# Optimization experiments

Hardware: AMD Instinct MI355X
Metric: run time of the kernel (lower is better)

The kernel has to match this reference:

```python
"""Hybrid parallel-head-group diffusion / flow-matching backbone: one inference step, DEPTH layers.

Every layer: adaLN-modulated RMSNorm -> single combined input projection partitioned into four
head groups (A: 2-D neighbourhood attention, B: multi-head latent attention, C: GQA with qk-RMSNorm
and 2-D axial rotary, D: differential attention), each branch multiplied by its own SiLU gate path,
concatenated -> single output projection -> gated residual add. Final RMSNorm.
Context tokens are an un-noised prefix: modulated by c_ctx, they read only context tokens and carry
no position. Latent tokens read their latent keys plus all cached context keys in one softmax.

Inputs: x_prompt (BATCH, SEQ, D_MODEL); x_sample (DEC_BATCH, DEC_SEQ, D_MODEL);
  cache_* (DEC_BATCH, DEPTH, PAST_LEN, ...) per-layer context tensors; c (DEC_BATCH, D_MODEL).
Returns (y_prompt, y_sample, new_a_k, new_a_v, new_b_ckv, new_b_kpe, new_c_k, new_c_v, new_d_k, new_d_v):
  y_prompt  (BATCH, SEQ, D_MODEL)
  y_sample  (DEC_BATCH, DEC_SEQ, D_MODEL)
  new_a_k, new_a_v  (BATCH, DEPTH, SEQ, A_HEADS, HEAD_DIM)   neighbourhood-attention context keys/values
  new_b_ckv (BATCH, DEPTH, SEQ, B_KV_LORA)                    normalised compressed KV latent
  new_b_kpe (BATCH, DEPTH, SEQ, B_ROPE)                       decoupled rotary key (unrotated on context)
  new_c_k, new_c_v  (BATCH, DEPTH, SEQ, C_KV_HEADS, HEAD_DIM) GQA context keys (RMS-normalised)/values
  new_d_k   (BATCH, DEPTH, SEQ, D_HEADS, 2, D_QK)             differential-attention context keys (k1,k2)
  new_d_v   (BATCH, DEPTH, SEQ, D_HEADS, D_V)                 differential-attention context values
"""
import math
import jax, jax.numpy as jnp
from jax import lax
import numpy as np

D_MODEL = 4096
BATCH = 16
SEQ = 256
DEPTH = 2
DEC_BATCH = 4
DEC_SEQ = 2048
PAST_LEN = 256

GRID_W = 64
HEAD_DIM = 128
D_MIX = D_MODEL
GROUP_W = D_MIX // 4
A_HEADS = GROUP_W // HEAD_DIM
A_KH = 8
A_KW = 16
B_HEADS = GROUP_W // HEAD_DIM
B_NOPE = 128
B_ROPE = 64
B_V = 128
B_Q_LORA = 3 * D_MODEL // 16
B_KV_LORA = 512
C_HEADS = GROUP_W // HEAD_DIM
C_KV_HEADS = 2
D_HEADS = GROUP_W // HEAD_DIM
D_QK = HEAD_DIM // 2
D_V = HEAD_DIM
ROPE_THETA = 10000.0
Q_BLOCK = 128
EPS = 1e-6
IN_SIZES = (A_HEADS * HEAD_DIM, A_HEADS * HEAD_DIM, A_HEADS * HEAD_DIM, GROUP_W,
            B_Q_LORA, B_KV_LORA, B_ROPE, GROUP_W,
            C_HEADS * HEAD_DIM, C_KV_HEADS * HEAD_DIM, C_KV_HEADS * HEAD_DIM, GROUP_W,
            D_HEADS * 2 * D_QK, D_HEADS * 2 * D_QK, D_HEADS * D_V, GROUP_W)
IN_COLS = sum(IN_SIZES)


def rmsnorm(x, g):
    xf = x.astype(jnp.float32)
    y = xf * lax.rsqrt(jnp.mean(xf * xf, axis=-1, keepdims=True) + EPS)
    return (y * g.astype(jnp.float32)).astype(x.dtype)


def rope_1d(x, pos):
    d = x.shape[-1]
    half = d // 2
    freqs = ROPE_THETA ** (-(jnp.arange(half, dtype=jnp.float32) * 2.0 / d))
    ang = pos.astype(jnp.float32)[:, None] * freqs[None, :]
    shape = (1, x.shape[1]) + (1,) * (x.ndim - 3) + (half,)
    cos = jnp.cos(ang).reshape(shape)
    sin = jnp.sin(ang).reshape(shape)
    xf = x.astype(jnp.float32)
    x1, x2 = xf[..., :half], xf[..., half:]
    return jnp.concatenate([x1 * cos - x2 * sin, x2 * cos + x1 * sin], axis=-1).astype(x.dtype)


def axial_rope(x):
    t = jnp.arange(x.shape[1])
    h = x.shape[-1] // 2
    return jnp.concatenate([rope_1d(x[..., :h], t // GRID_W), rope_1d(x[..., h:], t % GRID_W)], axis=-1)


def block_attn(q, k, v, scale):
    B, T, G, R, Dk = q.shape
    nb = T // Q_BLOCK
    qb = jnp.moveaxis(q.reshape(B, nb, Q_BLOCK, G, R, Dk), 1, 0)

    def one(qi):
        s = jnp.einsum('bqgrd,bsgd->bgrqs', qi, k, preferred_element_type=jnp.float32) * scale
        p = jax.nn.softmax(s, axis=-1)
        return jnp.einsum('bgrqs,bsge->bqgre', p.astype(v.dtype), v)

    o = lax.map(one, qb)
    return jnp.moveaxis(o, 0, 1).reshape(B, T, G, R, v.shape[-1])


def natten_attn(q, k, v, k_ctx, v_ctx, rpb):
    B, T, H, Dh = q.shape
    rows = T // GRID_W
    kh = min(A_KH, rows)
    r = jnp.arange(rows)
    start_r = jnp.clip(r - kh // 2, 0, rows - kh)
    row_idx = start_r[:, None] + jnp.arange(kh)[None, :]
    col = jnp.arange(GRID_W)
    start_c = jnp.clip(col - A_KW // 2, 0, GRID_W - A_KW)
    col_ok = (col[None, :] >= start_c[:, None]) & (col[None, :] < start_c[:, None] + A_KW)
    dr_idx = row_idx - r[:, None] + (A_KH - 1)
    dc_idx = jnp.clip(col[None, :] - col[:, None], -(A_KW - 1), A_KW - 1) + (A_KW - 1)
    bias = rpb.astype(jnp.float32)[:, dr_idx[:, None, :, None], dc_idx[None, :, None, :]]
    scale = Dh ** -0.5
    qg = q.reshape(B, rows, GRID_W, H, Dh)
    kg = k.reshape(B, rows, GRID_W, H, Dh)[:, row_idx]
    vg = v.reshape(B, rows, GRID_W, H, Dh)[:, row_idx]
    s_loc = jnp.einsum('brqhd,brkwhd->bhrqkw', qg, kg, preferred_element_type=jnp.float32) * scale
    s_loc = jnp.where(col_ok[None, None, None, :, None, :], s_loc + bias[None], -jnp.inf)
    s_ctx = jnp.einsum('brqhd,bshd->bhrqs', qg, k_ctx, preferred_element_type=jnp.float32) * scale
    nloc = kh * GRID_W
    s = jnp.concatenate([s_loc.reshape(B, H, rows, GRID_W, nloc), s_ctx], axis=-1)
    p = jax.nn.softmax(s, axis=-1).astype(v.dtype)
    p_loc = p[..., :nloc].reshape(B, H, rows, GRID_W, kh, GRID_W)
    p_ctx = p[..., nloc:]
    o = jnp.einsum('bhrqkw,brkwhd->brqhd', p_loc, vg) + jnp.einsum('bhrqs,bshd->brqhd', p_ctx, v_ctx)
    return o.reshape(B, T, H * Dh)


def mla_expand(ckv, kpe, w_ukv):
    B, S, _ = ckv.shape
    kv = jnp.einsum('bsc,ce->bse', ckv, w_ukv).reshape(B, S, B_HEADS, B_NOPE + B_V)
    k_nope, v = kv[..., :B_NOPE], kv[..., B_NOPE:]
    k_pe = jnp.broadcast_to(kpe[:, :, None, :], (B, S, B_HEADS, B_ROPE))
    return jnp.concatenate([k_nope, k_pe], axis=-1), v


def mla_attn(q, k, v):
    B, T = q.shape[:2]
    return block_attn(q[:, :, :, None], k, v, (B_NOPE + B_ROPE) ** -0.5).reshape(B, T, B_HEADS * B_V)


def gqa_attn(q, k, v):
    B, T = q.shape[:2]
    qg = q.reshape(B, T, C_KV_HEADS, C_HEADS // C_KV_HEADS, HEAD_DIM)
    return block_attn(qg, k, v, HEAD_DIM ** -0.5).reshape(B, T, C_HEADS * HEAD_DIM)


def diff_attn(q, k, v, lp, lam_init):
    B, T = q.shape[:2]
    S = k.shape[1]
    o = block_attn(q.reshape(B, T, D_HEADS * 2, 1, D_QK), k.reshape(B, S, D_HEADS * 2, D_QK),
                   jnp.repeat(v, 2, axis=2), D_QK ** -0.5)
    o = o.reshape(B, T, D_HEADS, 2, D_V).astype(jnp.float32)
    f32 = jnp.float32
    lam = (jnp.exp(jnp.sum(lp['d_lq1'].astype(f32) * lp['d_lk1'].astype(f32)))
           - jnp.exp(jnp.sum(lp['d_lq2'].astype(f32) * lp['d_lk2'].astype(f32))) + lam_init)
    od = o[..., 0, :] - lam * o[..., 1, :]
    od = rmsnorm(od, lp['d_subln']) * (1.0 - lam_init)
    return od.reshape(B, T, D_HEADS * D_V).astype(q.dtype)


def project(h, lp):
    B, T, _ = h.shape
    z = jnp.einsum('btd,de->bte', h, lp['w_in'])
    offsets = np.cumsum(IN_SIZES)[:-1].tolist()
    (a_q, a_k, a_v, a_z, b_cq, b_ckv, b_kpe, b_z,
     c_q, c_k, c_v, c_z, d_q, d_k, d_v, d_z) = jnp.split(z, offsets, axis=-1)
    b_q = jnp.einsum('btc,ce->bte', rmsnorm(b_cq, lp['b_q_norm']), lp['b_w_uq'])
    qs = (a_q.reshape(B, T, A_HEADS, HEAD_DIM),
          b_q.reshape(B, T, B_HEADS, B_NOPE + B_ROPE),
          rmsnorm(c_q.reshape(B, T, C_HEADS, HEAD_DIM), lp['c_q_norm']),
          d_q.reshape(B, T, D_HEADS, 2, D_QK))
    kvs = (a_k.reshape(B, T, A_HEADS, HEAD_DIM), a_v.reshape(B, T, A_HEADS, HEAD_DIM),
           rmsnorm(b_ckv, lp['b_kv_norm']), b_kpe,
           rmsnorm(c_k.reshape(B, T, C_KV_HEADS, HEAD_DIM), lp['c_k_norm']),
           c_v.reshape(B, T, C_KV_HEADS, HEAD_DIM),
           d_k.reshape(B, T, D_HEADS, 2, D_QK), d_v.reshape(B, T, D_HEADS, D_V))
    gates = (a_z, b_z, c_z, d_z)
    return qs, kvs, gates


def merge(outs, gates, w_out):
    y = jnp.concatenate([o * jax.nn.silu(z) for o, z in zip(outs, gates)], axis=-1)
    return jnp.einsum('bte,ed->btd', y, w_out)


def mix_context(h, lp, lam_init):
    B, T = h.shape[:2]
    qs, kvs, gates = project(h, lp)
    q_a, q_b, q_c, q_d = qs
    a_k, a_v, b_ckv, b_kpe, c_k, c_v, d_k, d_v = kvs
    o_a = block_attn(q_a[:, :, :, None], a_k, a_v, HEAD_DIM ** -0.5).reshape(B, T, A_HEADS * HEAD_DIM)
    k_b, v_b = mla_expand(b_ckv, b_kpe, lp['b_w_ukv'])
    o_b = mla_attn(q_b, k_b, v_b)
    o_c = gqa_attn(q_c, c_k, c_v)
    o_d = diff_attn(q_d, d_k, d_v, lp, lam_init)
    return merge((o_a, o_b, o_c, o_d), gates, lp['w_out']), kvs


def mix_latent(h, lp, ctx, lam_init):
    qs, kvs, gates = project(h, lp)
    q_a, q_b, q_c, q_d = qs
    a_k, a_v, b_ckv, b_kpe, c_k, c_v, d_k, d_v = kvs
    ca_k, ca_v, cb_ckv, cb_kpe, cc_k, cc_v, cd_k, cd_v = ctx
    o_a = natten_attn(q_a, a_k, a_v, ca_k, ca_v, lp['a_rpb'])
    q_b = jnp.concatenate([q_b[..., :B_NOPE], axial_rope(q_b[..., B_NOPE:])], axis=-1)
    k_bl, v_bl = mla_expand(b_ckv, axial_rope(b_kpe), lp['b_w_ukv'])
    k_bc, v_bc = mla_expand(cb_ckv, cb_kpe, lp['b_w_ukv'])
    o_b = mla_attn(q_b, jnp.concatenate([k_bl, k_bc], axis=1), jnp.concatenate([v_bl, v_bc], axis=1))
    o_c = gqa_attn(axial_rope(q_c), jnp.concatenate([axial_rope(c_k), cc_k], axis=1),
                   jnp.concatenate([c_v, cc_v], axis=1))
    o_d = diff_attn(axial_rope(q_d), jnp.concatenate([axial_rope(d_k), cd_k], axis=1),
                    jnp.concatenate([d_v, cd_v], axis=1), lp, lam_init)
    return merge((o_a, o_b, o_c, o_d), gates, lp['w_out'])


def modulate(x, g, mod):
    shift, scale, gate = jnp.split(mod, 3, axis=-1)
    return rmsnorm(x, g) * (1.0 + scale) + shift, gate


def setup_inputs(seed: int = 0) -> dict:
    key = jax.random.key(seed)
    ks = jax.random.split(key, 32)
    f32 = jnp.float32

    def nrm(k, shape, s=1.0):
        return jax.random.normal(k, shape, f32) * s

    def gain(k, shape):
        return 1.0 + 0.02 * jax.random.normal(k, shape, f32)

    return {
        'x_prompt': nrm(ks[0], (BATCH, SEQ, D_MODEL)),
        'x_sample': nrm(ks[1], (DEC_BATCH, DEC_SEQ, D_MODEL)),
        'cache_a_k': nrm(ks[2], (DEC_BATCH, DEPTH, PAST_LEN, A_HEADS, HEAD_DIM)),
        'cache_a_v': nrm(ks[3], (DEC_BATCH, DEPTH, PAST_LEN, A_HEADS, HEAD_DIM)),
        'cache_b_ckv': nrm(ks[4], (DEC_BATCH, DEPTH, PAST_LEN, B_KV_LORA)),
        'cache_b_kpe': nrm(ks[5], (DEC_BATCH, DEPTH, PAST_LEN, B_ROPE)),
        'cache_c_k': nrm(ks[6], (DEC_BATCH, DEPTH, PAST_LEN, C_KV_HEADS, HEAD_DIM)),
        'cache_c_v': nrm(ks[7], (DEC_BATCH, DEPTH, PAST_LEN, C_KV_HEADS, HEAD_DIM)),
        'cache_d_k': nrm(ks[8], (DEC_BATCH, DEPTH, PAST_LEN, D_HEADS, 2, D_QK)),
        'cache_d_v': nrm(ks[9], (DEC_BATCH, DEPTH, PAST_LEN, D_HEADS, D_V)),
        'c': nrm(ks[10], (DEC_BATCH, D_MODEL)),
        'c_ctx': nrm(ks[11], (D_MODEL,)),
        'norm_g': gain(ks[12], (DEPTH, D_MODEL)),
        'w_ada': nrm(ks[13], (DEPTH, D_MODEL, 3 * D_MODEL), 0.5 * D_MODEL ** -0.5),
        'b_ada': nrm(ks[14], (DEPTH, 3 * D_MODEL), 0.02),
        'w_in': nrm(ks[15], (DEPTH, D_MODEL, IN_COLS), D_MODEL ** -0.5),
        'w_out': nrm(ks[16], (DEPTH, D_MIX, D_MODEL), D_MIX ** -0.5),
        'a_rpb': nrm(ks[17], (DEPTH, A_HEADS, 2 * A_KH - 1, 2 * A_KW - 1), 0.1),
        'b_q_norm': gain(ks[18], (DEPTH, B_Q_LORA)),
        'b_w_uq': nrm(ks[19], (DEPTH, B_Q_LORA, B_HEADS * (B_NOPE + B_ROPE)), B_Q_LORA ** -0.5),
        'b_kv_norm': gain(ks[20], (DEPTH, B_KV_LORA)),
        'b_w_ukv': nrm(ks[21], (DEPTH, B_KV_LORA, B_HEADS * (B_NOPE + B_V)), B_KV_LORA ** -0.5),
        'c_q_norm': gain(ks[22], (DEPTH, HEAD_DIM)),
        'c_k_norm': gain(ks[23], (DEPTH, HEAD_DIM)),
        'd_lq1': nrm(ks[24], (DEPTH, D_QK), 0.1),
        'd_lk1': nrm(ks[25], (DEPTH, D_QK), 0.1),
        'd_lq2': nrm(ks[26], (DEPTH, D_QK), 0.1),
        'd_lk2': nrm(ks[27], (DEPTH, D_QK), 0.1),
        'd_subln': gain(ks[28], (DEPTH, D_V)),
        'final_norm_g': gain(ks[29], (D_MODEL,)),
    }


def reference(x_prompt, x_sample, cache_a_k, cache_a_v, cache_b_ckv, cache_b_kpe, cache_c_k, cache_c_v,
              cache_d_k, cache_d_v, c, c_ctx, norm_g, w_ada, b_ada, w_in, w_out, a_rpb, b_q_norm, b_w_uq,
              b_kv_norm, b_w_ukv, c_q_norm, c_k_norm, d_lq1, d_lk1, d_lq2, d_lk2, d_subln, final_norm_g):
    def layer_params(l):
        return dict(w_in=w_in[l], w_out=w_out[l], a_rpb=a_rpb[l], b_q_norm=b_q_norm[l], b_w_uq=b_w_uq[l],
                    b_kv_norm=b_kv_norm[l], b_w_ukv=b_w_ukv[l], c_q_norm=c_q_norm[l], c_k_norm=c_k_norm[l],
                    d_lq1=d_lq1[l], d_lk1=d_lk1[l], d_lq2=d_lq2[l], d_lk2=d_lk2[l], d_subln=d_subln[l])

    xp = x_prompt
    ctx_tensors = []
    silu_ctx = jax.nn.silu(c_ctx)
    for l in range(DEPTH):
        lp = layer_params(l)
        lam_init = 0.8 - 0.6 * math.exp(-0.3 * l)
        mod = jnp.einsum('d,de->e', silu_ctx, w_ada[l]) + b_ada[l]
        h, gate = modulate(xp, norm_g[l], mod)
        out, kvs = mix_context(h, lp, lam_init)
        xp = xp + gate * out
        ctx_tensors.append(kvs)
    y_prompt = rmsnorm(xp, final_norm_g)

    def stack_state(i):
        return jnp.stack([t[i] for t in ctx_tensors], axis=1)

    new_a_k = stack_state(0)
    new_a_v = stack_state(1)
    new_b_ckv = stack_state(2)
    new_b_kpe = stack_state(3)
    new_c_k = stack_state(4)
    new_c_v = stack_state(5)
    new_d_k = stack_state(6)
    new_d_v = stack_state(7)

    xs = x_sample
    silu_c = jax.nn.silu(c)
    for l in range(DEPTH):
        lp = layer_params(l)
        lam_init = 0.8 - 0.6 * math.exp(-0.3 * l)
        mod = (jnp.einsum('bd,de->be', silu_c, w_ada[l]) + b_ada[l])[:, None, :]
        h, gate = modulate(xs, norm_g[l], mod)
        ctx = (cache_a_k[:, l], cache_a_v[:, l], cache_b_ckv[:, l], cache_b_kpe[:, l],
               cache_c_k[:, l], cache_c_v[:, l], cache_d_k[:, l], cache_d_v[:, l])
        xs = xs + gate * mix_latent(h, lp, ctx, lam_init)
    y_sample = rmsnorm(xs, final_norm_g)

    return (y_prompt, y_sample, new_a_k, new_a_v, new_b_ckv, new_b_kpe, new_c_k, new_c_v, new_d_k, new_d_v)
```

## Files before the change

### kernel.hip

```cpp
#include <hip/hip_runtime.h>
#include <cstdio>
#include <cstdint>

#ifndef MK_MODE
#define MK_MODE 0
#endif
#ifndef NAIVE_ATTN
#define NAIVE_ATTN 0
#endif

#define LAS __attribute__((address_space(3)))
typedef unsigned short bf16_t;
typedef short bf16x8 __attribute__((ext_vector_type(8)));
typedef short s16x4 __attribute__((ext_vector_type(4)));
typedef float f32x4 __attribute__((ext_vector_type(4)));
typedef float f32x2 __attribute__((ext_vector_type(2)));
typedef float f32x16 __attribute__((ext_vector_type(16)));
typedef unsigned u32x4 __attribute__((ext_vector_type(4)));
typedef unsigned u32x2 __attribute__((ext_vector_type(2)));

constexpr int DM = 4096, NPB = 16, PSEQ = 256, NLB = 4, LSEQ = 2048, PAST = 256, DEPTH = 2;
constexpr int NP = NPB * PSEQ, NL = NLB * LSEQ, NTOK = NP + NL;
constexpr int LKV = LSEQ + PAST, NKV = NP + NLB * LKV;
constexpr int INC = 13120, LDZ = 13312;
constexpr float EPS = 1e-6f;
constexpr int ZC_AQ = 0, ZC_AK = 1024, ZC_AV = 2048, ZC_AZ = 3072, ZC_BCQ = 4096, ZC_BCKV = 4864, ZC_BZ = 5376, ZC_CQ = 6400, ZC_CK = 7424, ZC_CV = 7680,
              ZC_CZ = 7936, ZC_DQ = 8960, ZC_DK = 9984, ZC_DV = 11008, ZC_DZ = 12032, ZC_BKPE = 13056;
constexpr int LDQB = 1536, LDKVB = 2048, LDO = 5120;
constexpr size_t O_YP = 0, O_YS = 16777216, O_AK = 50331648, O_AV = 58720256, O_BCKV = 67108864, O_BKPE = 71303168, O_CK = 71827456, O_CV = 73924608,
                 O_DK = 76021760, O_DV = 84410368, O_END = 92798976;
constexpr size_t MiB = 1u << 20;
constexpr size_t WS_CTL = 0, CTL_BYTES = 1 * MiB;
constexpr int CW_BAR = 4096;
constexpr int CW_Q = 8192;
constexpr size_t CTL_MOD = 65536;
constexpr size_t WS_TAB = 1 * MiB;
constexpr size_t WS_BT1 = 2 * MiB, BT1_L = (size_t)LDZ * DM * 2;
constexpr size_t WS_BT2 = WS_BT1 + 2 * BT1_L, BT2_L = (size_t)DM * DM * 2;
constexpr size_t WS_BUQ = WS_BT2 + 2 * BT2_L, BUQ_L = (size_t)1536 * 768 * 2;
constexpr size_t WS_BUKV = WS_BUQ + 2 * BUQ_L, BUKV_L = (size_t)2048 * 512 * 2;
constexpr size_t WS_H = WS_BUKV + 2 * BUKV_L;
constexpr size_t WS_Z = WS_H + (size_t)NTOK * DM * 2;
constexpr size_t WS_QB = WS_Z + (size_t)NKV * LDZ * 2;
constexpr size_t WS_KVB = WS_QB + (size_t)NKV * LDQB * 2;
constexpr size_t WS_OB = WS_KVB + (size_t)NKV * LDKVB * 2;
constexpr size_t WS_Y = WS_OB + (size_t)NTOK * LDO * 2;
constexpr size_t WS_X = WS_Y + (size_t)NTOK * DM * 2;
constexpr size_t WS_END = WS_X + (size_t)NTOK * DM * 4;
static_assert(WS_BT1 % 256 == 0 && WS_BT2 % 256 == 0 && WS_BUQ % 256 == 0 && WS_BUKV % 256 == 0 && WS_H % 256 == 0 && WS_Z % 256 == 0 && WS_QB % 256 == 0 && WS_KVB % 256 == 0 &&
              WS_OB % 256 == 0 && WS_Y % 256 == 0 && WS_X % 256 == 0, "ws alignment");
constexpr int TB_C64 = 0, TB_S64 = 1024, TB_C128 = 2048, TB_S128 = 4096, TB_LAM = 6144;
constexpr int RING_BYTES = 131072, MISC_OFF = RING_BYTES + 320, LDS_BYTES = 147456;
constexpr int NWAVES = 8, NTHR = 512;

#define LDS_WAIT() asm volatile("s_waitcnt lgkmcnt(0)" ::: "memory")
#define VM_WAIT() asm volatile("s_waitcnt vmcnt(0)" ::: "memory")
__device__ __forceinline__ unsigned f2bf(float f) { unsigned u = __builtin_bit_cast(unsigned, f); return (u + 0x7fffu + ((u >> 16) & 1u)) >> 16; }
__device__ __forceinline__ unsigned pk2(float lo, float hi) { return f2bf(lo) | (f2bf(hi) << 16); }
__device__ __forceinline__ float bf2f(unsigned short b) { return __builtin_bit_cast(float, ((unsigned)b) << 16); }
__device__ __forceinline__ float bflo(unsigned w) { return __builtin_bit_cast(float, w << 16); }
__device__ __forceinline__ float bfhi(unsigned w) { return __builtin_bit_cast(float, w & 0xffff0000u); }
__device__ __forceinline__ unsigned cvt_pk_bf16(float lo, float hi) { unsigned r; asm volatile("v_cvt_pk_bf16_f32 %0, %1, %2" : "=v"(r) : "v"(lo), "v"(hi)); return r; }
template <int M> __device__ __forceinline__ float shx(float x) {
    if constexpr (M < 32) return __builtin_bit_cast(float, __builtin_amdgcn_ds_swizzle(__builtin_bit_cast(int, x), (M << 10) | 0x1f));
    else { auto rr = __builtin_amdgcn_permlane32_swap(__builtin_bit_cast(unsigned, x), __builtin_bit_cast(unsigned, x), false, false);
           return __builtin_bit_cast(float, (unsigned)rr[0]) == x ? __builtin_bit_cast(float, (unsigned)rr[1]) : __builtin_bit_cast(float, (unsigned)rr[0]); }
}
__device__ __forceinline__ float wave_sum(float v) {
    v += shx<1>(v); v += shx<2>(v); v += shx<4>(v); v += shx<8>(v); v += shx<16>(v);
    auto rr = __builtin_amdgcn_permlane32_swap(__builtin_bit_cast(unsigned, v), __builtin_bit_cast(unsigned, v), false, false);
    return __builtin_bit_cast(float, (unsigned)rr[0]) + __builtin_bit_cast(float, (unsigned)rr[1]);
}
__device__ __forceinline__ float wave_max(float v) {
    v = fmaxf(v, shx<1>(v)); v = fmaxf(v, shx<2>(v)); v = fmaxf(v, shx<4>(v)); v = fmaxf(v, shx<8>(v)); v = fmaxf(v, shx<16>(v));
    auto rr = __builtin_amdgcn_permlane32_swap(__builtin_bit_cast(unsigned, v), __builtin_bit_cast(unsigned, v), false, false);
    return fmaxf(__builtin_bit_cast(float, (unsigned)rr[0]), __builtin_bit_cast(float, (unsigned)rr[1]));
}
__device__ __forceinline__ float silu_f(float x) { return x / (1.0f + __expf(-x)); }
__device__ __forceinline__ int kvrow_of_tok(int tok) { if (tok < NP) return tok; const int r = tok - NP; return NP + (r >> 11) * LKV + (r & 2047); }

namespace pg8 {
constexpr int BM = 256, BK = 64, HALF = 128, HTB = HALF * BK * 2, STAGE_BYTES = 8 * HTB, NXCD = 8, WGM = 8;
__host__ __device__ __forceinline__ int lds_byte(int r, int c) { const int st = (r >> 4) * 2 + (c >> 5), rr = r & 15, cc = c & 31, ob = rr * 64 + cc * 2; return st * 1024 + (ob ^ (((ob >> 9) & 1) << 5)); }
__host__ __device__ __forceinline__ void stage_rc(int b, int& R, int& C) { const int st = b / 1024, sb = b % 1024, swz = sb ^ (((sb >> 9) & 1) << 5); R = (st >> 1) * 16 + swz / 64; C = (st & 1) * 32 + (swz % 64) / 2; }
__host__ __device__ __forceinline__ int perm32(int rho) { const int n = rho >> 4, i = rho & 15; return 8 * (i >> 2) + 4 * n + (i & 3); }

struct Unit { int pm, pn; };
struct Gemm { const bf16_t* A; const bf16_t* Bt; int M, N, K, lda, ldb; };

struct StaticOrder {
    int nM, nN, nwg, G, c;
    __host__ __device__ void init(int M, int N, int G_, int c_) { nM = M / BM; nN = N / BM; nwg = nM * nN; G = G_; c = c_; }
    __host__ __device__ bool next(int i, Unit& u) const {
        const long L = (long)i * G + c; if (L >= nwg) return false;
        int wgid = (int)L; { const int q = nwg / NXCD, r = nwg % NXCD, xcd = wgid % NXCD, off = wgid / NXCD; wgid = (xcd < r ? xcd * (q + 1) : r * (q + 1) + (xcd - r) * q) + off; }
        const int nig = WGM * nN, gid = wgid / nig, fm = gid * WGM, gsz = (nM - fm) < WGM ? (nM - fm) : WGM;
        u.pm = fm + ((wgid % nig) % gsz); u.pn = (wgid % nig) / gsz; return true;
    }
    __device__ __forceinline__ void a_ready(const Unit&) const {}
    __device__ __forceinline__ void done(const Unit&) const {}
};

struct EpiBf16 {
    static constexpr bool PERM = true;
    bf16_t* O; int ldc; int remap;
    __device__ __forceinline__ void operator()(const f32x4 (&acc)[2][2][4][2], const Unit& u, int wr, int wc, int fr, int fq) const {
        int pmo = u.pm; if (remap && pmo >= 16) { const int j = pmo - 16; pmo = 16 + (j >> 3) * 9 + (j & 7); }
        const int row0 = pmo * BM + wr * 64 + fr, col0 = u.pn * BM + wc * 32 + 8 * fq;
#pragma unroll
        for (int ai = 0; ai < 2; ++ai)
#pragma unroll
            for (int m = 0; m < 4; ++m) { bf16_t* rowp = O + (size_t)(row0 + ai * HALF + m * 16) * ldc + col0;
#pragma unroll
                for (int bj = 0; bj < 2; ++bj) { const f32x4 v0 = acc[ai][bj][m][0], v1 = acc[ai][bj][m][1];
                    u32x4 w; w.x = cvt_pk_bf16(v0[0], v0[1]); w.y = cvt_pk_bf16(v0[2], v0[3]); w.z = cvt_pk_bf16(v1[0], v1[1]); w.w = cvt_pk_bf16(v1[2], v1[3]);
                    *(u32x4*)(rowp + bj * HALF) = w; } }
    }
};
struct EpiRes {
    static constexpr bool PERM = false;
    const float* xinP; const float* xinL; float* xout; const float* gate;
    __device__ __forceinline__ void operator()(const f32x4 (&acc)[2][2][4][2], const Unit& u, int wr, int wc, int fr, int fq) const {
        const int row0 = u.pm * BM + wr * 64 + fr, col0 = u.pn * BM + wc * 32 + 4 * fq;
        const int v = u.pm < 16 ? 0 : 1 + ((u.pm - 16) >> 3);
        const float* gv = gate + (size_t)v * 12288 + col0;
        const float* xb = u.pm < 16 ? xinP + (size_t)row0 * DM : xinL + (size_t)(row0 - NP) * DM;
        f32x4 g4[2][2];
#pragma unroll
        for (int bj = 0; bj < 2; ++bj)
#pragma unroll
            for (int n = 0; n < 2; ++n) g4[bj][n] = *(const f32x4*)(gv + bj * HALF + n * 16);
#pragma unroll
        for (int ai = 0; ai < 2; ++ai)
#pragma unroll
            for (int m = 0; m < 4; ++m) { const size_t ro = (size_t)(ai * HALF + m * 16) * DM + col0; float* op = xout + (size_t)row0 * DM + ro; const float* ip = xb + ro;
#pragma unroll
                for (int bj = 0; bj < 2; ++bj)
#pragma unroll
                    for (int n = 0; n < 2; ++n) { const f32x4 x4 = *(const f32x4*)(ip + bj * HALF + n * 16); *(f32x4*)(op + bj * HALF + n * 16) = x4 + g4[bj][n] * acc[ai][bj][m][n]; } }
    }
};

template <class Epi, class Sched>
__device__ __forceinline__ void gemm_phase(LAS unsigned char* lds, const Gemm g, const Sched& S, const Epi& E) {
    int tid_ = threadIdx.x; asm volatile("" : "+v"(tid_));
    const int tid = tid_, wid = __builtin_amdgcn_readfirstlane(tid >> 6), lane = tid & 63, wr = wid >> 2, wc = wid & 3, fr = lane & 15, fq = lane >> 4;
    const int K = g.K, nt = K / BK;
    unsigned voffA[2], voffB[2];
#pragma unroll
    for (int i = 0; i < 2; ++i) { int R, C; stage_rc(tid * 16 + i * 8192, R, C); const int Rb = Epi::PERM ? ((R & ~31) + perm32(R & 31)) : R;
        voffA[i] = (unsigned)(R * g.lda + C) * 2u; voffB[i] = (unsigned)(Rb * g.ldb + C) * 2u; }
    const size_t kstep = (size_t)(BK * 2);
    const size_t hstepA = (size_t)HALF * g.lda * 2, hstepB = (size_t)HALF * g.ldb * 2;
    const size_t tstepA = 2 * hstepA, tstepB = 2 * hstepB;
    const unsigned ldsw = (unsigned)wid * 1024u;
    const int aoff = lds_byte(wr * 64 + fr, fq * 8), boff = lds_byte(wc * 32 + fr, fq * 8);
#define PG8_SA(b, h) (((b) * 2 + (h)) * HTB)
#define PG8_SB(b, h) ((4 + (b) * 2 + (h)) * HTB)
#define PG8_STAGE(bufoff, gbase, voff) do { _Pragma("unroll") for (int _i = 0; _i < 2; ++_i) \
        __builtin_amdgcn_global_load_lds((const unsigned*)((const char*)(gbase) + (voff)[_i]), (LAS unsigned*)(lds + (bufoff) + ldsw + _i * 8192), 16, 0, 0); } while (0)
#define PG8_LDA(dst, b, h) do { _Pragma("unroll") for (int m = 0; m < 4; ++m) _Pragma("unroll") for (int k = 0; k < 2; ++k) dst[m][k] = *(const LAS bf16x8*)(lds + PG8_SA(b, h) + aoff + m * 2048 + k * 1024); } while (0)
#define PG8_LDB(dst, b, h) do { _Pragma("unroll") for (int n = 0; n < 2; ++n) _Pragma("unroll") for (int k = 0; k < 2; ++k) dst[n][k] = *(const LAS bf16x8*)(lds + PG8_SB(b, h) + boff + n * 2048 + k * 1024); } while (0)
#define PG8_MMA(ai, bj, At, Bt) do { __builtin_amdgcn_s_setprio(1); _Pragma("unroll") for (int m = 0; m < 4; ++m) _Pragma("unroll") for (int n = 0; n < 2; ++n) _Pragma("unroll") for (int k = 0; k < 2; ++k) \
        acc[ai][bj][m][n] = __builtin_amdgcn_mfma_f32_16x16x32_bf16(Bt[n][k], At[m][k], acc[ai][bj][m][n], 0, 0, 0); __builtin_amdgcn_s_setprio(0); } while (0)
#define PG8_WAIT_V(n) asm volatile("s_waitcnt vmcnt(" #n ")" ::: "memory")
#define PG8_WAIT_L(n) asm volatile("s_waitcnt lgkmcnt(" #n ")" ::: "memory")
#define PG8_BAR __builtin_amdgcn_s_barrier()
#define PG8_SCHED __builtin_amdgcn_sched_barrier(0)
    Unit cur, nxt; int ui = 0;
    if (!S.next(0, cur)) return;
    f32x4 acc[2][2][4][2];
#pragma unroll
    for (int a = 0; a < 2; ++a)
#pragma unroll
        for (int b = 0; b < 2; ++b)
#pragma unroll
            for (int m = 0; m < 4; ++m)
#pragma unroll
                for (int n = 0; n < 2; ++n) acc[a][b][m][n] = (f32x4){0.f, 0.f, 0.f, 0.f};
    bf16x8 At[4][2], B0[2][2], B1[2][2];
    const char* cA = (const char*)g.A + (size_t)cur.pm * tstepA; const char* cB = (const char*)g.Bt + (size_t)cur.pn * tstepB;
    S.a_ready(cur);
    PG8_STAGE(PG8_SB(0, 0), cB, voffB); PG8_STAGE(PG8_SA(0, 0), cA, voffA); PG8_STAGE(PG8_SB(0, 1), cB + hstepB, voffB); PG8_STAGE(PG8_SA(0, 1), cA + hstepA, voffA);
    if (wr == 1) PG8_BAR;
    PG8_WAIT_V(4); PG8_BAR;
    PG8_STAGE(PG8_SB(1, 0), cB + kstep, voffB); PG8_STAGE(PG8_SA(1, 0), cA + kstep, voffA); PG8_STAGE(PG8_SB(1, 1), cB + hstepB + kstep, voffB);
    PG8_WAIT_V(6); PG8_BAR;
    for (;;) {
        const bool has_next = S.next(ui + 1, nxt);
        const char* nA = has_next ? (const char*)g.A + (size_t)nxt.pm * tstepA : cA; const char* nB = has_next ? (const char*)g.Bt + (size_t)nxt.pn * tstepB : cB;
        for (int t = 0; t < nt; t += 2) {
            const bool last = (t == nt - 2);
            const char* a1 = cA + (size_t)(t + 1) * kstep;
            const char* a2 = last ? nA : cA + (size_t)(t + 2) * kstep; const char* b2 = last ? nB : cB + (size_t)(t + 2) * kstep;
            const char* a3 = a2 + kstep; const char* b3 = b2 + kstep;
            if (last && has_next) S.a_ready(nxt);
            PG8_LDB(B0, 0, 0); PG8_SCHED; PG8_LDA(At, 0, 0); PG8_STAGE(PG8_SA(1, 1), a1 + hstepA, voffA);
            PG8_WAIT_L(8); PG8_BAR; PG8_WAIT_L(0); PG8_MMA(0, 0, At, B0); PG8_BAR; PG8_SCHED;
            PG8_LDB(B1, 0, 1); PG8_STAGE(PG8_SB(0, 0), b2, voffB);
            PG8_BAR; PG8_WAIT_L(0); PG8_MMA(0, 1, At, B1); PG8_BAR;
            PG8_LDA(At, 0, 1); PG8_STAGE(PG8_SA(0, 0), a2, voffA);
            PG8_BAR; PG8_WAIT_L(0); PG8_MMA(1, 0, At, B0); PG8_BAR; PG8_SCHED;
            PG8_STAGE(PG8_SB(0, 1), b2 + hstepB, voffB);
            PG8_WAIT_V(6); PG8_BAR; PG8_MMA(1, 1, At, B1); PG8_BAR;
            PG8_LDB(B0, 1, 0); PG8_SCHED; PG8_LDA(At, 1, 0); PG8_STAGE(PG8_SA(0, 1), a2 + hstepA, voffA);
            PG8_WAIT_L(8); PG8_BAR; PG8_WAIT_L(0); PG8_MMA(0, 0, At, B0); PG8_BAR; PG8_SCHED;
            PG8_LDB(B1, 1, 1); PG8_STAGE(PG8_SB(1, 0), b3, voffB);
            PG8_BAR; PG8_WAIT_L(0); PG8_MMA(0, 1, At, B1); PG8_BAR;
            PG8_LDA(At, 1, 1); PG8_STAGE(PG8_SA(1, 0), a3, voffA);
            PG8_BAR; PG8_WAIT_L(0); PG8_MMA(1, 0, At, B0); PG8_BAR; PG8_SCHED;
            PG8_STAGE(PG8_SB(1, 1), b3 + hstepB, voffB);
            PG8_WAIT_V(6); PG8_BAR; PG8_MMA(1, 1, At, B1); PG8_BAR;
        }
        E(acc, cur, wr, wc, fr, fq); S.done(cur);
        if (!has_next) break;
#pragma unroll
        for (int a = 0; a < 2; ++a)
#pragma unroll
            for (int b = 0; b < 2; ++b)
#pragma unroll
                for (int m = 0; m < 4; ++m)
#pragma unroll
                    for (int n = 0; n < 2; ++n) acc[a][b][m][n] = (f32x4){0.f, 0.f, 0.f, 0.f};
        cur = nxt; cA = nA; cB = nB; ++ui;
    }
    PG8_WAIT_V(0);
    if (wr == 0) PG8_BAR;
    PG8_BAR;
#undef PG8_SA
#undef PG8_SB
#undef PG8_STAGE
#undef PG8_LDA
#undef PG8_LDB
#undef PG8_MMA
#undef PG8_WAIT_V
#undef PG8_WAIT_L
#undef PG8_BAR
#undef PG8_SCHED
}
}

struct AttnUnit {
    const bf16_t* Q; int ldq;
    const bf16_t* K; int ldk;
    const bf16_t* Kpe;
    const bf16_t* V; int ldv;
    bf16_t* O;
    int nkeys;
    int nt, ntreal, nfirst, base1, base2;
    float scale;
    int masked;
    int tq0;
    const float* rpb;
};

__host__ __device__ __forceinline__ int attn_nunits(int sect, int rnd) {
    if (rnd == 0) return sect == 2 ? 512 : 256;
    return sect == 0 ? 128 : sect == 1 ? 256 : sect == 2 ? 256 : 0;
}
__device__ __forceinline__ AttnUnit make_unit(int sect, int rnd, int idx, int l, bf16_t* z, bf16_t* qb, bf16_t* kvb, bf16_t* ob, const float* a_rpb) {
    AttnUnit U; U.Kpe = nullptr; U.masked = 0; U.tq0 = 0; U.rpb = nullptr;
    int tok0, kq0, kk0, h, grp;
    if (rnd == 0) {
        const int qblk = idx & 7; int lb;
        if (sect == 2) { h = (idx >> 3) & 15; lb = idx >> 7; } else { h = (idx >> 3) & 7; lb = idx >> 6; }
        tok0 = NP + lb * LSEQ + qblk * 256; kk0 = NP + lb * LKV; kq0 = kk0 + qblk * 256; U.nkeys = LKV;
        grp = sect == 0 ? 1 : sect == 1 ? 2 : sect == 2 ? 3 : 0;
        if (sect == 3) { U.masked = 1; U.tq0 = qblk * 256; U.rpb = a_rpb + (size_t)(l * 8 + h) * 465; }
    } else {
        int pb;
        if (sect == 2) { h = idx & 15; pb = idx >> 4; grp = 3; }
        else if (sect == 0) { h = idx & 7; pb = idx >> 3; grp = 1; }
        else { const int i2 = idx & 127; h = i2 & 7; pb = i2 >> 3; grp = idx < 128 ? 2 : 0; }
        tok0 = pb * 256; kk0 = tok0; kq0 = tok0; U.nkeys = PSEQ;
    }
    const bf16_t* zq = z + (size_t)kq0 * LDZ; const bf16_t* zk = z + (size_t)kk0 * LDZ;
    if (grp == 0) { U.Q = zq + ZC_AQ + h * 128; U.ldq = LDZ; U.K = zk + ZC_AK + h * 128; U.ldk = LDZ; U.V = zk + ZC_AV + h * 128; U.ldv = LDZ; U.scale = 0.08838834764831845f; U.O = ob + (size_t)tok0 * LDO + h * 128; }
    else if (grp == 1) { U.Q = qb + (size_t)kq0 * LDQB + h * 192; U.ldq = LDQB; U.K = kvb + (size_t)kk0 * LDKVB + h * 256; U.ldk = LDKVB; U.Kpe = zk + ZC_BKPE; U.V = kvb + (size_t)kk0 * LDKVB + h * 256 + 128; U.ldv = LDKVB;
        U.scale = 0.07216878364870323f; U.O = ob + (size_t)tok0 * LDO + 1024 + h * 128; }
    else if (grp == 2) { U.Q = zq + ZC_CQ + h * 128; U.ldq = LDZ; U.K = zk + ZC_CK + (h >> 2) * 128; U.ldk = LDZ; U.V = zk + ZC_CV + (h >> 2) * 128; U.ldv = LDZ; U.scale = 0.08838834764831845f; U.O = ob + (size_t)tok0 * LDO + 2048 + h * 128; }
    else { U.Q = zq + ZC_DQ + h * 64; U.ldq = LDZ; U.K = zk + ZC_DK + h * 64; U.ldk = LDZ; U.V = zk + ZC_DV + (h >> 1) * 128; U.ldv = LDZ; U.scale = 0.125f; U.O = ob + (size_t)tok0 * LDO + 3072 + h * 128; }
    if (U.masked) {
        const int r0 = U.tq0 >> 6; int lo = r0 - 4; lo = lo < 0 ? 0 : (lo > 24 ? 24 : lo); int hs = r0 + 3 - 4; hs = hs < 0 ? 0 : (hs > 24 ? 24 : hs); const int hiR = hs + 7;
        U.ntreal = 4 + (hiR - lo + 1); U.nt = (U.ntreal + 1) & ~1; U.nfirst = 4; U.base1 = 32; U.base2 = lo;
    } else { U.nt = U.nkeys / 64; U.ntreal = U.nt; U.nfirst = U.nt; U.base1 = 0; U.base2 = 0; }
    return U;
}

__device__ __forceinline__ void naive_unit(const AttnUnit& U, int DK, LAS float* sc_all, LAS float* q_all) {
    const int wid = threadIdx.x >> 6, lane = threadIdx.x & 63;
    LAS float* sc = sc_all + wid * 2304; LAS float* qf = q_all + wid * 192;
    const int nkeys = U.nkeys;
    for (int rr = 0; rr < 32; ++rr) {
        const int row = wid * 32 + rr;
        const bf16_t* qp = U.Q + (size_t)row * U.ldq;
        for (int d = lane; d < DK; d += 64) qf[d] = bf2f(qp[d]);
        LDS_WAIT(); asm volatile("" ::: "memory");
        float mx = -3e38f;
        const int t = U.tq0 + row, qr = t >> 6, qc = t & 63;
        int srw = qr - 4; srw = srw < 0 ? 0 : (srw > 24 ? 24 : srw); int scw = qc - 8; scw = scw < 0 ? 0 : (scw > 48 ? 48 : scw);
        for (int k0 = 0; k0 < nkeys; k0 += 64) {
            const int k = k0 + lane; const bf16_t* kp = U.K + (size_t)k * U.ldk; float dot = 0.f;
            const int d1 = DK < 128 ? DK : 128;
            for (int d = 0; d < d1; d += 8) { const u32x4 w = *(const u32x4*)(kp + d);
                dot += bflo(w.x) * qf[d] + bfhi(w.x) * qf[d + 1] + bflo(w.y) * qf[d + 2] + bfhi(w.y) * qf[d + 3] + bflo(w.z) * qf[d + 4] + bfhi(w.z) * qf[d + 5] + bflo(w.w) * qf[d + 6] + bfhi(w.w) * qf[d + 7]; }
            if (DK == 192) { const bf16_t* kp2 = U.Kpe + (size_t)k * LDZ;
                for (int d = 0; d < 64; d += 8) { const u32x4 w = *(const u32x4*)(kp2 + d); const int e = 128 + d;
                    dot += bflo(w.x) * qf[e] + bfhi(w.x) * qf[e + 1] + bflo(w.y) * qf[e + 2] + bfhi(w.y) * qf[e + 3] + bflo(w.z) * qf[e + 4] + bfhi(w.z) * qf[e + 5] + bflo(w.w) * qf[e + 6] + bfhi(w.w) * qf[e + 7]; } }
            float s = dot * U.scale;
            if (U.masked && k < LSEQ) { const int kr = k >> 6, kc = k & 63;
                const bool ok = kr >= srw && kr < srw + 8 && kc >= scw && kc < scw + 16;
                int dc = kc - qc; dc = dc < -15 ? -15 : (dc > 15 ? 15 : dc); dc += 15; const int dr = kr - qr + 7;
                const float b = U.rpb[ok ? dr * 31 + dc : 0];
                s = ok ? s + b : -3e38f; }
            sc[k] = s; mx = fmaxf(mx, s);
        }
        mx = wave_max(mx);
        LDS_WAIT(); asm volatile("" ::: "memory");
        float sum = 0.f;
        for (int k = lane; k < nkeys; k += 64) { const float s = sc[k]; const float p = s > -1e37f ? __expf(s - mx) : 0.f; sc[k] = p; sum += p; }
        sum = wave_sum(sum);
        LDS_WAIT(); asm volatile("" ::: "memory");
        const float inv = 1.0f / sum;
        float a0 = 0.f, a1 = 0.f;
        for (int k = 0; k < nkeys; ++k) { const float p = sc[k]; const bf16_t* vp = U.V + (size_t)k * U.ldv; a0 += p * bf2f(vp[lane]); a1 += p * bf2f(vp[64 + lane]); }
        bf16_t* op = U.O + (size_t)row * LDO; op[lane] = (bf16_t)f2bf(a0 * inv); op[64 + lane] = (bf16_t)f2bf(a1 * inv);
        LDS_WAIT(); asm volatile("" ::: "memory");
    }
}

namespace att {
constexpr float THR = 8.f;
#define SBAR() __builtin_amdgcn_sched_barrier(0)
__device__ __forceinline__ int crow(int r, int hi) { return (r & 3) + 8 * (r >> 2) + 4 * hi; }
__device__ __forceinline__ void partialSM(f32x16& p0, f32x16& p1, float& m_reg, float& mn, float& alpha, float C, float thr_raw) {
    float pmax = p0[0];
#pragma unroll
    for (int r = 1; r < 16; ++r) pmax = fmaxf(pmax, p0[r]);
#pragma unroll
    for (int r = 0; r < 16; ++r) pmax = fmaxf(pmax, p1[r]);
    { auto rr = __builtin_amdgcn_permlane32_swap(__float_as_uint(pmax), __float_as_uint(pmax), false, false);
      pmax = fmaxf(__uint_as_float(rr[0]), __uint_as_float(rr[1])); }
    if (__builtin_expect(__all(pmax - m_reg <= thr_raw), 1)) { mn = m_reg; alpha = 1.f; }
    else { mn = fmaxf(m_reg, pmax); alpha = __builtin_amdgcn_exp2f((m_reg - mn) * C); m_reg = mn; }
    const float mnC = -mn * C;
#pragma unroll
    for (int r = 0; r < 16; ++r) p0[r] = fmaf(p0[r], C, mnC);
#pragma unroll
    for (int r = 0; r < 16; ++r) p1[r] = fmaf(p1[r], C, mnC);
#pragma unroll
    for (int r = 0; r < 16; ++r) p0[r] = __builtin_amdgcn_exp2f(p0[r]);
}
__device__ __forceinline__ void finishSM(f32x16& p0, f32x16& p1, float alpha, float& l_reg, bf16x8& pa0, bf16x8& pa1, bf16x8& pa2, bf16x8& pa3) {
#pragma unroll
    for (int r = 0; r < 16; ++r) p1[r] = __builtin_amdgcn_exp2f(p1[r]);
    float ps = 0;
#pragma unroll
    for (int r = 0; r < 16; ++r) ps += p0[r];
#pragma unroll
    for (int r = 0; r < 16; ++r) ps += p1[r];
    { auto rr = __builtin_amdgcn_permlane32_swap(__float_as_uint(ps), __float_as_uint(ps), false, false);
      ps = __uint_as_float(rr[0]) + __uint_as_float(rr[1]); }
    l_reg = l_reg * alpha + ps;
#define PK4(P, BASE, OUT) do { unsigned a0 = cvt_pk_bf16(P[BASE + 0], P[BASE + 1]), a1 = cvt_pk_bf16(P[BASE + 2], P[BASE + 3]);   \
    unsigned b0 = cvt_pk_bf16(P[BASE + 4], P[BASE + 5]), b1 = cvt_pk_bf16(P[BASE + 6], P[BASE + 7]);                              \
    auto r0 = __builtin_amdgcn_permlane32_swap(a0, b0, false, false); auto r1 = __builtin_amdgcn_permlane32_swap(a1, b1, false, false); \
    u32x4 w = {r0[0], r1[0], r0[1], r1[1]}; OUT = *reinterpret_cast<bf16x8*>(&w); } while (0)
    PK4(p0, 0, pa0); PK4(p0, 8, pa1); PK4(p1, 0, pa2); PK4(p1, 8, pa3);
#undef PK4
}
template <int DK> __device__ __forceinline__ int kswz(int row, int colB) { return row * (DK * 2) + (colB ^ ((row & 7) << 4)); }
template <int DK> __device__ __forceinline__ void qkt(f32x16& p0, f32x16& p1, const char* Ks, const bf16x8* qr, const char* qlds, int r32, int hi) {
    p0 = f32x16{}; p1 = f32x16{};
#pragma unroll
    for (int d0 = 0; d0 < DK / 16; ++d0) { const int cb = (d0 * 16 + hi * 8) * 2;
        const bf16x8 b0 = *reinterpret_cast<const bf16x8*>(Ks + kswz<DK>(r32, cb));
        const bf16x8 b1 = *reinterpret_cast<const bf16x8*>(Ks + kswz<DK>(32 + r32, cb));
        bf16x8 q; if (d0 < 8) q = qr[d0]; else q = *reinterpret_cast<const bf16x8*>(qlds + (d0 - 8) * 8192);
        p0 = __builtin_amdgcn_mfma_f32_32x32x16_bf16(b0, q, p0, 0, 0, 0);
        p1 = __builtin_amdgcn_mfma_f32_32x32x16_bf16(b1, q, p1, 0, 0, 0); }
}
__device__ __forceinline__ int v_st(int k, int c) { const int kk = (k & ~0xC) | ((k & 4) << 1) | ((k & 8) >> 1); return ((kk >> 3) * 4 + (c >> 5)) * 512 + ((kk & 7) * 32 + (c & 31)) * 2; }
__device__ __forceinline__ int v_rd_base(int lane) { return ((lane & 3) << 3) | (((lane >> 2) & 3) << 6) | (((lane >> 4) & 1) << 5) | (((lane >> 5) & 1) << 8); }
constexpr int v_rd_off(int d0, int ks, int half) { return d0 * 512 + ks * 4096 + half * 2048; }
template <int OFF> __device__ __forceinline__ s16x4 tr_read(int vb) {
    s16x4 r; asm volatile("ds_read_b64_tr_b16 %0, %1 offset:%2" : "=&v"(r) : "v"(vb), "i"(OFF) : "memory"); return r;
}
template <int D0> __device__ __forceinline__ void pv_one(f32x16& od, int vb, bf16x8 pa0, bf16x8 pa1, bf16x8 pa2, bf16x8 pa3) {
    const s16x4 l0 = tr_read<v_rd_off(D0, 0, 0)>(vb), h0 = tr_read<v_rd_off(D0, 0, 1)>(vb), l1 = tr_read<v_rd_off(D0, 1, 0)>(vb), h1 = tr_read<v_rd_off(D0, 1, 1)>(vb);
    const s16x4 l2 = tr_read<v_rd_off(D0, 2, 0)>(vb), h2 = tr_read<v_rd_off(D0, 2, 1)>(vb), l3 = tr_read<v_rd_off(D0, 3, 0)>(vb), h3 = tr_read<v_rd_off(D0, 3, 1)>(vb);
    asm volatile("s_waitcnt lgkmcnt(0)" ::: "memory"); SBAR();
#define PK(L, H) (bf16x8){L[0], L[1], L[2], L[3], H[0], H[1], H[2], H[3]}
    od = __builtin_amdgcn_mfma_f32_32x32x16_bf16(pa0, PK(l0, h0), od, 0, 0, 0);
    od = __builtin_amdgcn_mfma_f32_32x32x16_bf16(pa1, PK(l1, h1), od, 0, 0, 0);
    od = __builtin_amdgcn_mfma_f32_32x32x16_bf16(pa2, PK(l2, h2), od, 0, 0, 0);
    od = __builtin_amdgcn_mfma_f32_32x32x16_bf16(pa3, PK(l3, h3), od, 0, 0, 0);
#undef PK
}
__device__ __forceinline__ void pv_d0(f32x16* o, int vb, bf16x8 pa0, bf16x8 pa1, bf16x8 pa2, bf16x8 pa3) {
    pv_one<0>(o[0], vb, pa0, pa1, pa2, pa3); pv_one<1>(o[1], vb, pa0, pa1, pa2, pa3); pv_one<2>(o[2], vb, pa0, pa1, pa2, pa3); pv_one<3>(o[3], vb, pa0, pa1, pa2, pa3);
}

template <int DK, bool MASK>
__device__ __forceinline__ void attn_body(const AttnUnit& U, char* lds) {
    constexpr int SHM_V = 16384, SHM_K = 64 * DK * 2, ND0 = DK / 16, NKC = DK / 64, CPR = DK / 8, SD = 1;
    int tid_ = threadIdx.x; asm volatile("" : "+v"(tid_));
    const int tid = tid_, wid = __builtin_amdgcn_readfirstlane(tid >> 6), lane = tid & 63, r32 = lane & 31, hi = lane >> 5;
    char* V_lds = lds; char* K_lds = lds + 2 * SHM_V;
    float* wsf = (float*)(lds + 2 * SHM_V + 2 * SHM_K) + wid * 64; float* li_l = wsf; float* al_l = wsf + 32;
    float* rpb_l = (float*)(lds + 2 * SHM_V + 2 * SHM_K + 2048);
    const float Cc = U.scale * 1.4426950408889634f, thr_raw = THR / U.scale;
    constexpr int NQR = ND0 < 8 ? ND0 : 8;
    const char* qlds = lds + 2 * SHM_V + 2 * SHM_K + 4096 + tid * 16;
    float m_reg = -1e30f, l_reg = 0; f32x16 o[4] = {}; bf16x8 qr[NQR];
    { const bf16_t* Qw = U.Q + (long)(wid * 32 + r32) * U.ldq + hi * 8;
#pragma unroll
      for (int d0 = 0; d0 < NQR; ++d0) qr[d0] = *reinterpret_cast<const bf16x8*>(Qw + d0 * 16);
#pragma unroll
      for (int d0 = 8; d0 < ND0; ++d0) *(bf16x8*)(lds + 2 * SHM_V + 2 * SHM_K + 4096 + tid * 16 + (d0 - 8) * 8192) = *reinterpret_cast<const bf16x8*>(Qw + d0 * 16); }
    int qrw = 0, srw = 0, qc = 0; unsigned vm0 = 0, vm1 = 0;
    if constexpr (MASK) {
        qrw = (U.tq0 >> 6) + (wid >> 1); srw = qrw - 4; srw = srw < 0 ? 0 : (srw > 24 ? 24 : srw);
        qc = 32 * (wid & 1) + r32; int scq = qc - 8; scq = scq < 0 ? 0 : (scq > 48 ? 48 : scq);
#pragma unroll
        for (int r = 0; r < 16; ++r) { const int k0 = crow(r, hi), k1 = 32 + k0; vm0 |= (unsigned)(k0 >= scq && k0 < scq + 16) << r; vm1 |= (unsigned)(k1 >= scq && k1 < scq + 16) << r; }
        const float isc = 1.0f / U.scale;
        if (tid < 465) rpb_l[tid] = U.rpb[tid] * isc;
    }
    const int sr = tid >> 4, sc = (tid & 15) * 8, vst0 = v_st(sr, sc), vst1 = v_st(32 + sr, sc);
    const int vo0 = sr * U.ldv + sc, vo1 = (32 + sr) * U.ldv + sc, vts = 64 * U.ldv;
    int ko[NKC], kst[NKC]; bool kpe[NKC];
#pragma unroll
    for (int i = 0; i < NKC; ++i) { const int c = tid + i * 512, row = c / CPR, cc = c % CPR;
        kpe[i] = (DK == 192 && cc >= 16);
        ko[i] = kpe[i] ? row * LDZ + (cc - 16) * 8 : row * U.ldk + cc * 8;
        kst[i] = kswz<DK>(row, cc * 16); }
    const int ktsn = 64 * U.ldk, ktsp = 64 * LDZ;
    const int vb0 = (int)(uintptr_t)V_lds + v_rd_base(lane);
    struct Slot { bf16x8 vs0, vs1, ks[NKC]; } sl[SD];
#define KT_OF(j) ((j) < U.nfirst ? U.base1 + (j) : U.base2 + (j) - U.nfirst)
#define SLOAD(i, j) do { const int kt_ = KT_OF(j); sl[i].vs0 = *reinterpret_cast<const bf16x8*>(U.V + (vo0 + kt_ * vts)); sl[i].vs1 = *reinterpret_cast<const bf16x8*>(U.V + (vo1 + kt_ * vts)); \
    _Pragma("unroll") for (int c_ = 0; c_ < NKC; ++c_) sl[i].ks[c_] = kpe[c_] ? *reinterpret_cast<const bf16x8*>(U.Kpe + (ko[c_] + kt_ * ktsp)) : *reinterpret_cast<const bf16x8*>(U.K + (ko[c_] + kt_ * ktsn)); } while (0)
#define SWRITE(b, i) do { *(bf16x8*)(V_lds + (b) * SHM_V + vst0) = sl[i].vs0; *(bf16x8*)(V_lds + (b) * SHM_V + vst1) = sl[i].vs1; \
    _Pragma("unroll") for (int c_ = 0; c_ < NKC; ++c_) *(bf16x8*)(K_lds + (b) * SHM_K + kst[c_]) = sl[i].ks[c_]; } while (0)
#define SWAIT() do { if constexpr (SD == 1) asm volatile("s_waitcnt vmcnt(0)" ::: "memory"); else if constexpr (NKC == 1) asm volatile("s_waitcnt vmcnt(3)" ::: "memory"); else asm volatile("s_waitcnt vmcnt(4)" ::: "memory"); } while (0)
#define RESC(a) do { if (__any((a) < 1.f)) { if (hi == 0) al_l[r32] = (a); asm volatile("s_waitcnt lgkmcnt(0)" ::: "memory"); \
    _Pragma("unroll") for (int d = 0; d < 4; ++d) _Pragma("unroll") for (int r = 0; r < 16; ++r) o[d][r] *= al_l[crow(r, hi)]; } } while (0)
#define MASKB(P0, P1, j) do { if constexpr (MASK) { const int kt_ = KT_OF(j); \
    if ((j) >= U.ntreal || (kt_ < 32 && (kt_ < srw || kt_ > srw + 7))) { _Pragma("unroll") for (int r = 0; r < 16; ++r) { P0[r] = -1e30f; P1[r] = -1e30f; } } \
    else if (kt_ < 32) { const int bi_ = (kt_ - qrw + 7) * 31 + 15 - qc; \
        _Pragma("unroll") for (int r = 0; r < 16; ++r) { const int kc_ = crow(r, hi); const bool v0_ = (vm0 >> r) & 1u, v1_ = (vm1 >> r) & 1u; \
            const float b0_ = rpb_l[v0_ ? bi_ + kc_ : 0], b1_ = rpb_l[v1_ ? bi_ + kc_ + 32 : 0]; \
            P0[r] = v0_ ? P0[r] + b0_ : -1e30f; P1[r] = v1_ ? P1[r] + b1_ : -1e30f; } } } } while (0)
    f32x16 pA0, pA1, pB0, pB1; float mnA, mnB, alA, alB; bf16x8 pa0, pa1, pa2, pa3; const int NT = U.nt;
    constexpr int SE = 0, SO = SD - 1;
    SLOAD(SE, 0); asm volatile("s_waitcnt vmcnt(0)" ::: "memory"); SWRITE(0, SE); __syncthreads();
    qkt<DK>(pA0, pA1, K_lds, qr, qlds, r32, hi); MASKB(pA0, pA1, 0); partialSM(pA0, pA1, m_reg, mnA, alA, Cc, thr_raw);
    SLOAD(SO, 1); if constexpr (SD == 2) { if (2 < NT) SLOAD(SE, 2); }
    SWAIT(); SWRITE(1, SO); __syncthreads();
    for (int j = 1; j + 1 < NT; j += 2) {
        SBAR(); qkt<DK>(pB0, pB1, K_lds + SHM_K, qr, qlds, r32, hi);
        finishSM(pA0, pA1, alA, l_reg, pa0, pa1, pa2, pa3); SBAR();
        SLOAD(SO, j + SD); SBAR();
        pv_d0(o, vb0, pa0, pa1, pa2, pa3); MASKB(pB0, pB1, j); partialSM(pB0, pB1, m_reg, mnB, alB, Cc, thr_raw);
        __syncthreads(); SWAIT(); SWRITE(0, SE);
        RESC(alB); __syncthreads();
        SBAR(); qkt<DK>(pA0, pA1, K_lds, qr, qlds, r32, hi);
        finishSM(pB0, pB1, alB, l_reg, pa0, pa1, pa2, pa3); SBAR();
        if (SD == 1 || j + 3 < NT) SLOAD(SE, j + 1 + SD); SBAR();
        pv_d0(o, vb0 + SHM_V, pa0, pa1, pa2, pa3); MASKB(pA0, pA1, j + 1); partialSM(pA0, pA1, m_reg, mnA, alA, Cc, thr_raw);
        __syncthreads(); SWAIT(); SWRITE(1, SO);
        RESC(alA); __syncthreads();
    }
    SBAR(); qkt<DK>(pB0, pB1, K_lds + SHM_K, qr, qlds, r32, hi);
    finishSM(pA0, pA1, alA, l_reg, pa0, pa1, pa2, pa3); SBAR();
    pv_d0(o, vb0, pa0, pa1, pa2, pa3); MASKB(pB0, pB1, NT - 1); partialSM(pB0, pB1, m_reg, mnB, alB, Cc, thr_raw);
    __syncthreads(); RESC(alB);
    finishSM(pB0, pB1, alB, l_reg, pa0, pa1, pa2, pa3); SBAR();
    pv_d0(o, vb0 + SHM_V, pa0, pa1, pa2, pa3);
    if (hi == 0) li_l[r32] = l_reg; asm volatile("s_waitcnt lgkmcnt(0)" ::: "memory");
    bf16_t* Ow = U.O + (long)(wid * 32) * LDO;
#pragma unroll
    for (int r = 0; r < 16; ++r) { const int orow = crow(r, hi); const float rl = __builtin_amdgcn_rcpf(li_l[orow]);
#pragma unroll
        for (int d0 = 0; d0 < 4; ++d0) Ow[(long)orow * LDO + d0 * 32 + r32] = (bf16_t)f2bf(o[d0][r] * rl); }
    __syncthreads();
#undef KT_OF
#undef SLOAD
#undef SWRITE
#undef SWAIT
#undef RESC
#undef MASKB
}
}

#define XB_TMO      128
#define XB_XCNT(j)  (256  + 64 * (j))
#define XB_XSUB(j)  (1280 + 64 * (j))
#define XB_XGEN(j)  (2304 + 64 * (j))
#define XB_TOP      3328
#define XB_TOPGEN   3392
#define XCD_BAR_WORDS 3456
#define XB_SPIN_CAP (1u << 22)
__device__ __forceinline__ unsigned xb_ld(unsigned* p)              { return __hip_atomic_load(p, __ATOMIC_RELAXED, __HIP_MEMORY_SCOPE_AGENT); }
__device__ __forceinline__ unsigned xb_add(unsigned* p, unsigned v) { return __hip_atomic_fetch_add(p, v, __ATOMIC_RELAXED, __HIP_MEMORY_SCOPE_AGENT); }
__device__ __forceinline__ unsigned xb_xcc_id() { return (unsigned)__builtin_amdgcn_s_getreg((3 << 11) | 20) & 0xFu; }
#define XB_SPIN(cond, bar) do { unsigned _sp = 0; while (cond) { __builtin_amdgcn_s_sleep(1); \
    if ((++_sp & 255u) == 0u) { if (xb_ld(&(bar)[XB_TMO])) break; if (_sp > XB_SPIN_CAP) { atomicAdd(&(bar)[XB_TMO], 1u); break; } } } } while (0)
struct XcdBarrier { unsigned* bar; unsigned x; volatile LAS unsigned* st; };
__device__ __forceinline__ XcdBarrier xcd_barrier_post(unsigned* bar, volatile LAS unsigned* st) {
    XcdBarrier b; b.bar = bar; b.x = xb_xcc_id(); b.st = st;
    if (threadIdx.x == 0) (void)xb_add(&bar[XB_XCNT(b.x)], 1u);
    return b;
}
__device__ __forceinline__ void xcd_barrier_complete(unsigned* bar, unsigned x, unsigned& nloc, unsigned& nx) {
    const unsigned G = gridDim.x * gridDim.y * gridDim.z;
    unsigned sum, cnt, mine, sp = 0u;
    for (;;) {
        sum = 0u; cnt = 0u; mine = 0u;
#pragma unroll
        for (unsigned j = 0; j < 16; ++j) { const unsigned c = xb_ld(&bar[XB_XCNT(j)]); sum += c; cnt += (c > 0u) ? 1u : 0u; mine = (j == x) ? c : mine; }
        if (sum == G) break;
        __builtin_amdgcn_s_sleep(1);
        if ((++sp & 255u) == 0u) { if (xb_ld(&bar[XB_TMO])) break; if (sp > XB_SPIN_CAP) { atomicAdd(&bar[XB_TMO], 1u); break; } }
    }
    nloc = mine > 0u ? mine : 1u; nx = cnt > 0u ? cnt : 1u;
}
__device__ __forceinline__ void xcd_barrier(const XcdBarrier& b) {
    asm volatile("s_waitcnt vmcnt(0)" ::: "memory");
    __syncthreads();
    if (threadIdx.x == 0) {
        unsigned* bar = b.bar;
        __builtin_amdgcn_s_waitcnt(0);
        unsigned nloc = b.st[0], nx = b.st[1];
        if (nloc == 0u) { xcd_barrier_complete(bar, b.x, nloc, nx); b.st[0] = nloc; b.st[1] = nx; }
        const unsigned old = xb_add(&bar[XB_XSUB(b.x)], 1u);
        const unsigned gen = old / nloc;
        if (old + 1u == (gen + 1u) * nloc) {
            __builtin_amdgcn_fence(__ATOMIC_RELEASE, "agent");
            asm volatile("s_waitcnt vmcnt(0)" ::: "memory");
            const unsigned og = xb_add(&bar[XB_TOP], 1u);
            const unsigned tg = og / nx;
            if (og + 1u == (tg + 1u) * nx) xb_add(&bar[XB_TOPGEN], 1u);
            else XB_SPIN(xb_ld(&bar[XB_TOPGEN]) == tg, bar);
            __builtin_amdgcn_fence(__ATOMIC_ACQUIRE, "agent");
            xb_add(&bar[XB_XGEN(b.x)], 1u);
            asm volatile("s_waitcnt vmcnt(0)" ::: "memory");
        } else {
            XB_SPIN(xb_ld(&bar[XB_XGEN(b.x)]) == gen, bar);
            __builtin_amdgcn_fence(__ATOMIC_ACQUIRE, "agent");
            asm volatile("s_waitcnt vmcnt(0)" ::: "memory");
        }
    }
    __syncthreads();
}

struct Params { const float* in[30]; float* out; unsigned char* ws; int ph_lo, ph_hi; };
enum { I_XP = 0, I_XS, I_CAK, I_CAV, I_CBCKV, I_CBKPE, I_CCK, I_CCV, I_CDK, I_CDV, I_C, I_CCTX, I_NORMG, I_WADA, I_BADA, I_WIN, I_WOUT, I_RPB, I_BQN, I_WUQ, I_BKVN, I_WUKV,
       I_CQN, I_CKN, I_LQ1, I_LK1, I_LQ2, I_LK2, I_SUBLN, I_FNG };

__device__ __forceinline__ void transpose_item(const float* __restrict__ W, int ldw, int k0, int nsrc0, bf16_t* __restrict__ WT, int K, int ndst0, LAS float* scr, int lane) {
#pragma unroll 8
    for (int i = 0; i < 32; ++i) { const int kk = 2 * i + (lane >> 5); scr[kk * 33 + (lane & 31)] = W[(size_t)(k0 + kk) * ldw + nsrc0 + (lane & 31)]; }
    LDS_WAIT(); asm volatile("" ::: "memory");
    const int c = lane & 7;
#pragma unroll
    for (int j = 0; j < 4; ++j) { const int n = (lane >> 3) + 8 * j; const LAS float* s = scr + (8 * c) * 33 + n;
        u32x4 o; o.x = pk2(s[0 * 33], s[1 * 33]); o.y = pk2(s[2 * 33], s[3 * 33]); o.z = pk2(s[4 * 33], s[5 * 33]); o.w = pk2(s[6 * 33], s[7 * 33]);
        *(u32x4*)(WT + (size_t)(ndst0 + n) * K + k0 + 8 * c) = o; }
    LDS_WAIT(); asm volatile("" ::: "memory");
}

#define PH_IDS() int tid_ = threadIdx.x; asm volatile("" : "+v"(tid_)); const int lane = tid_ & 63, wave = __builtin_amdgcn_readfirstlane(tid_ >> 6), NGW = gridDim.x * NWAVES, gw = blockIdx.x * NWAVES + wave; (void)wave
__device__ __forceinline__ void ph_prologue(const Params& P, LAS unsigned char* lds) {
    PH_IDS();
    unsigned char* ws = P.ws;
    for (int it = gw; it < 2048; it += NGW) {
        const int l = it >> 10, dch = (it >> 4) & 63, cb = it & 15;
        const float* W = P.in[I_WADA] + (size_t)l * DM * 12288 + (size_t)(dch * 64) * 12288 + cb * 768 + lane * 4;
        f32x4 acc[5][3];
#pragma unroll
        for (int v = 0; v < 5; ++v)
#pragma unroll
            for (int j = 0; j < 3; ++j) acc[v][j] = (f32x4){0.f, 0.f, 0.f, 0.f};
#pragma unroll 2
        for (int r = 0; r < 64; ++r) {
            const int d = dch * 64 + r;
            float s[5]; s[0] = silu_f(P.in[I_CCTX][d]);
#pragma unroll
            for (int v = 1; v < 5; ++v) s[v] = silu_f(P.in[I_C][(v - 1) * DM + d]);
            f32x4 w[3];
#pragma unroll
            for (int j = 0; j < 3; ++j) w[j] = *(const f32x4*)(W + (size_t)r * 12288 + j * 256);
#pragma unroll
            for (int v = 0; v < 5; ++v)
#pragma unroll
                for (int j = 0; j < 3; ++j) acc[v][j] += w[j] * s[v];
        }
        float* mod = (float*)(ws + WS_CTL + CTL_MOD) + (size_t)l * 5 * 12288;
#pragma unroll
        for (int j = 0; j < 3; ++j) { const int col = cb * 768 + j * 256 + lane * 4;
            f32x4 b = (f32x4){0.f, 0.f, 0.f, 0.f}; if (dch == 0) b = *(const f32x4*)(P.in[I_BADA] + (size_t)l * 12288 + col);
#pragma unroll
            for (int v = 0; v < 5; ++v) { const f32x4 a = acc[v][j] + b; float* mp = mod + (size_t)v * 12288 + col;
                atomicAdd(mp + 0, a[0]); atomicAdd(mp + 1, a[1]); atomicAdd(mp + 2, a[2]); atomicAdd(mp + 3, a[3]); } }
    }
    if (gw == NGW - 1) {
        float* tab = (float*)(ws + WS_TAB);
        for (int i = lane; i < 1024; i += 64) { const int pos = i >> 4, j = i & 15; const float fr = powf(10000.0f, -(float)j / 16.0f), a = (float)pos * fr; tab[TB_C64 + i] = cosf(a); tab[TB_S64 + i] = sinf(a); }
        for (int i = lane; i < 2048; i += 64) { const int pos = i >> 5, j = i & 31; const float fr = powf(10000.0f, -(float)j / 32.0f), a = (float)pos * fr; tab[TB_C128 + i] = cosf(a); tab[TB_S128 + i] = sinf(a); }
        for (int l = 0; l < 2; ++l) {
            const float d1 = wave_sum(P.in[I_LQ1][l * 64 + lane] * P.in[I_LK1][l * 64 + lane]), d2 = wave_sum(P.in[I_LQ2][l * 64 + lane] * P.in[I_LK2][l * 64 + lane]);
            const float lam_init = 0.8f - 0.6f * expf(-0.3f * (float)l);
            if (lane == 0) { tab[TB_LAM + 2 * l] = expf(d1) - expf(d2) + lam_init; tab[TB_LAM + 2 * l + 1] = lam_init; }
        }
    }
    LAS float* scr = (LAS float*)(lds + wave * 16384);
    constexpr int IT_IN = 64 * 410, IT_OUT = 64 * 128, IT_UQ = 12 * 48, IT_UKV = 8 * 64, IT_PAD = 192, IT_L = IT_IN + IT_OUT + IT_UQ + IT_UKV + IT_PAD;
    for (int it = gw; it < 2 * IT_L; it += NGW) {
        const int l = it / IT_L; int r = it - l * IT_L;
        if (r < IT_IN) { const int kb = r / 410, nb = r - kb * 410, nn = nb * 32; const int ns = nn < 5376 ? nn : (nn < 13056 ? nn + 64 : nn - 13056 + 5376);
            transpose_item(P.in[I_WIN] + (size_t)l * DM * INC, INC, kb * 64, ns, (bf16_t*)(ws + WS_BT1 + l * BT1_L), DM, nn, scr, lane); continue; }
        r -= IT_IN;
        if (r < IT_OUT) { const int kb = r >> 7, nb = r & 127; transpose_item(P.in[I_WOUT] + (size_t)l * DM * DM, DM, kb * 64, nb * 32, (bf16_t*)(ws + WS_BT2 + l * BT2_L), DM, nb * 32, scr, lane); continue; }
        r -= IT_OUT;
        if (r < IT_UQ) { const int kb = r / 48, nb = r - kb * 48; transpose_item(P.in[I_WUQ] + (size_t)l * 768 * 1536, 1536, kb * 64, nb * 32, (bf16_t*)(ws + WS_BUQ + l * BUQ_L), 768, nb * 32, scr, lane); continue; }
        r -= IT_UQ;
        if (r < IT_UKV) { const int kb = r >> 6, nb = r & 63; transpose_item(P.in[I_WUKV] + (size_t)l * 512 * 2048, 2048, kb * 64, nb * 32, (bf16_t*)(ws + WS_BUKV + l * BUKV_L), 512, nb * 32, scr, lane); continue; }
        r -= IT_UKV;
        { u32x4* p = (u32x4*)((bf16_t*)(ws + WS_BT1 + l * BT1_L) + (size_t)(INC + r) * DM) + lane;
#pragma unroll
          for (int j = 0; j < 8; ++j) p[64 * j] = (u32x4){0u, 0u, 0u, 0u}; }
    }
}

__device__ __forceinline__ void ph_norm(const Params& P, int l) {
    PH_IDS();
    const float* mod = (const float*)(P.ws + WS_CTL + CTL_MOD) + (size_t)l * 5 * 12288;
    const float* g = P.in[I_NORMG] + (size_t)l * DM;
    bf16_t* H = (bf16_t*)(P.ws + WS_H);
    for (int tok = gw; tok < NTOK; tok += NGW) {
        const float* xr = l == 0 ? (tok < NP ? P.in[I_XP] + (size_t)tok * DM : P.in[I_XS] + (size_t)(tok - NP) * DM) : (const float*)(P.ws + WS_X) + (size_t)tok * DM;
        const int v = tok < NP ? 0 : 1 + ((tok - NP) >> 11);
        const float* mv = mod + (size_t)v * 12288;
        f32x4 x[16]; float ss = 0.f;
#pragma unroll
        for (int j = 0; j < 16; ++j) { x[j] = *(const f32x4*)(xr + (j * 64 + lane) * 4); ss += (x[j][0] * x[j][0] + x[j][1] * x[j][1]) + (x[j][2] * x[j][2] + x[j][3] * x[j][3]); }
        const float rstd = 1.0f / sqrtf(wave_sum(ss) * (1.0f / DM) + EPS);
        bf16_t* hr = H + (size_t)tok * DM;
#pragma unroll
        for (int j = 0; j < 16; ++j) { const int c = (j * 64 + lane) * 4; const f32x4 gg = *(const f32x4*)(g + c), sh = *(const f32x4*)(mv + c), scl = *(const f32x4*)(mv + 4096 + c);
            const f32x4 y = (x[j] * rstd) * gg * (scl + 1.0f) + sh;
            u32x2 w; w.x = pk2(y[0], y[1]); w.y = pk2(y[2], y[3]); *(u32x2*)(hr + c) = w; }
    }
}

__device__ __forceinline__ void ld16(const bf16_t* p, float (&x)[16]) { const u32x4 a = *(const u32x4*)p, b = *(const u32x4*)(p + 8);
    x[0] = bflo(a.x); x[1] = bfhi(a.x); x[2] = bflo(a.y); x[3] = bfhi(a.y); x[4] = bflo(a.z); x[5] = bfhi(a.z); x[6] = bflo(a.w); x[7] = bfhi(a.w);
    x[8] = bflo(b.x); x[9] = bfhi(b.x); x[10] = bflo(b.y); x[11] = bfhi(b.y); x[12] = bflo(b.z); x[13] = bfhi(b.z); x[14] = bflo(b.w); x[15] = bfhi(b.w); }
__device__ __forceinline__ void st16(bf16_t* p, const float (&x)[16]) { u32x4 a, b; a.x = pk2(x[0], x[1]); a.y = pk2(x[2], x[3]); a.z = pk2(x[4], x[5]); a.w = pk2(x[6], x[7]);
    b.x = pk2(x[8], x[9]); b.y = pk2(x[10], x[11]); b.z = pk2(x[12], x[13]); b.w = pk2(x[14], x[15]); *(u32x4*)p = a; *(u32x4*)(p + 8) = b; }
__device__ __forceinline__ void st16f(float* p, const float (&x)[16]) {
#pragma unroll
    for (int j = 0; j < 4; ++j) *(f32x4*)(p + 4 * j) = (f32x4){x[4 * j], x[4 * j + 1], x[4 * j + 2], x[4 * j + 3]}; }
__device__ __forceinline__ void ld4(const bf16_t* p, float (&x)[4]) { const u32x2 a = *(const u32x2*)p; x[0] = bflo(a.x); x[1] = bfhi(a.x); x[2] = bflo(a.y); x[3] = bfhi(a.y); }
__device__ __forceinline__ void st4(bf16_t* p, const float (&x)[4]) { u32x2 a; a.x = pk2(x[0], x[1]); a.y = pk2(x[2], x[3]); *(u32x2*)p = a; }
__device__ __forceinline__ void cvt16(const float* src, bf16_t* dst) { float x[16];
#pragma unroll
    for (int j = 0; j < 4; ++j) { const f32x4 v = *(const f32x4*)(src + 4 * j); x[4 * j] = v[0]; x[4 * j + 1] = v[1]; x[4 * j + 2] = v[2]; x[4 * j + 3] = v[3]; }
    st16(dst, x); }

__device__ __forceinline__ void ph_post(const Params& P, int l) {
    PH_IDS();
    bf16_t* Z = (bf16_t*)(P.ws + WS_Z);
    const float* tab = (const float*)(P.ws + WS_TAB);
    float* out = P.out;
    for (int r = gw; r < NKV; r += NGW) {
        bf16_t* zr = Z + (size_t)r * LDZ;
        bool lat = false; int t = 0, pb = 0, lb = 0, cp = -1;
        if (r < NP) { pb = r >> 8; t = r & 255; }
        else { const int rr = r - NP; lb = rr / LKV; const int s = rr - lb * LKV; if (s < LSEQ) { lat = true; t = s; } else cp = s - LSEQ; }
        if (cp >= 0) {
            const size_t ci = (size_t)(lb * 2 + l) * PAST + cp;
            cvt16(P.in[I_CAK] + ci * 1024 + lane * 16, zr + ZC_AK + lane * 16);
            cvt16(P.in[I_CAV] + ci * 1024 + lane * 16, zr + ZC_AV + lane * 16);
            cvt16(P.in[I_CDK] + ci * 1024 + lane * 16, zr + ZC_DK + lane * 16);
            cvt16(P.in[I_CDV] + ci * 1024 + lane * 16, zr + ZC_DV + lane * 16);
            { const f32x4 a = *(const f32x4*)(P.in[I_CCK] + ci * 256 + lane * 4); float x[4] = {a[0], a[1], a[2], a[3]}; st4(zr + ZC_CK + lane * 4, x); }
            { const f32x4 a = *(const f32x4*)(P.in[I_CCV] + ci * 256 + lane * 4); float x[4] = {a[0], a[1], a[2], a[3]}; st4(zr + ZC_CV + lane * 4, x); }
            { const f32x4 a = *(const f32x4*)(P.in[I_CBCKV] + ci * 512 + lane * 8), b = *(const f32x4*)(P.in[I_CBCKV] + ci * 512 + lane * 8 + 4);
              u32x4 w; w.x = pk2(a[0], a[1]); w.y = pk2(a[2], a[3]); w.z = pk2(b[0], b[1]); w.w = pk2(b[2], b[3]); *(u32x4*)(zr + ZC_BCKV + lane * 8) = w; }
            zr[ZC_BKPE + lane] = (bf16_t)f2bf(P.in[I_CBKPE][ci * 64 + lane]);
            continue;
        }
        const size_t po = (size_t)(pb * 2 + l) * PSEQ + t;
        const int prow = t >> 6, pcol = t & 63;
        { float x[3][4]; float ss = 0.f;
#pragma unroll
          for (int j = 0; j < 3; ++j) { ld4(zr + ZC_BCQ + (lane + 64 * j) * 4, x[j]); ss += (x[j][0] * x[j][0] + x[j][1] * x[j][1]) + (x[j][2] * x[j][2] + x[j][3] * x[j][3]); }
          const float rstd = 1.0f / sqrtf(wave_sum(ss) * (1.0f / 768.0f) + EPS);
#pragma unroll
          for (int j = 0; j < 3; ++j) { const f32x4 g = *(const f32x4*)(P.in[I_BQN] + (size_t)l * 768 + (lane + 64 * j) * 4);
              float y[4] = {x[j][0] * rstd * g[0], x[j][1] * rstd * g[1], x[j][2] * rstd * g[2], x[j][3] * rstd * g[3]}; st4(zr + ZC_BCQ + (lane + 64 * j) * 4, y); } }
        { const u32x4 w = *(const u32x4*)(zr + ZC_BCKV + lane * 8);
          float x[8] = {bflo(w.x), bfhi(w.x), bflo(w.y), bfhi(w.y), bflo(w.z), bfhi(w.z), bflo(w.w), bfhi(w.w)}; float ss = 0.f;
#pragma unroll
          for (int e = 0; e < 8; ++e) ss += x[e] * x[e];
          const float rstd = 1.0f / sqrtf(wave_sum(ss) * (1.0f / 512.0f) + EPS);
          const f32x4 g0 = *(const f32x4*)(P.in[I_BKVN] + (size_t)l * 512 + lane * 8), g1 = *(const f32x4*)(P.in[I_BKVN] + (size_t)l * 512 + lane * 8 + 4);
          float y[8] = {x[0] * rstd * g0[0], x[1] * rstd * g0[1], x[2] * rstd * g0[2], x[3] * rstd * g0[3], x[4] * rstd * g1[0], x[5] * rstd * g1[1], x[6] * rstd * g1[2], x[7] * rstd * g1[3]};
          u32x4 o; o.x = pk2(y[0], y[1]); o.y = pk2(y[2], y[3]); o.z = pk2(y[4], y[5]); o.w = pk2(y[6], y[7]); *(u32x4*)(zr + ZC_BCKV + lane * 8) = o;
          if (!lat) { float* op = out + O_BCKV + po * 512 + lane * 8; *(f32x4*)op = (f32x4){y[0], y[1], y[2], y[3]}; *(f32x4*)(op + 4) = (f32x4){y[4], y[5], y[6], y[7]}; } }
        { const float x = bf2f(zr[ZC_BKPE + lane]);
          if (!lat) out[O_BKPE + po * 64 + lane] = x;
          else { const float xp = shx<16>(x); const int pos = lane < 32 ? prow : pcol, j = lane & 15; const float cs = tab[TB_C64 + pos * 16 + j], sn = tab[TB_S64 + pos * 16 + j];
              const float y = (lane & 16) ? x * cs + xp * sn : x * cs - xp * sn; zr[ZC_BKPE + lane] = (bf16_t)f2bf(y); } }
        { float x[16]; ld16(zr + ZC_CQ + lane * 16, x); float ss = 0.f;
#pragma unroll
          for (int e = 0; e < 16; ++e) ss += x[e] * x[e];
          ss += shx<1>(ss); ss += shx<2>(ss); ss += shx<4>(ss);
          const float rstd = 1.0f / sqrtf(ss * (1.0f / 128.0f) + EPS); const int lh = lane & 7;
#pragma unroll
          for (int e = 0; e < 16; ++e) x[e] = x[e] * rstd * P.in[I_CQN][l * 128 + lh * 16 + e];
          if (lat) { const int q = lh >> 1, pos = q < 2 ? prow : pcol, fb = (lh & 1) * 16; const bool second = q & 1;
#pragma unroll
              for (int e = 0; e < 16; ++e) { const float xp = shx<2>(x[e]); const float cs = tab[TB_C128 + pos * 32 + fb + e], sn = tab[TB_S128 + pos * 32 + fb + e];
                  x[e] = second ? x[e] * cs + xp * sn : x[e] * cs - xp * sn; } }
          st16(zr + ZC_CQ + lane * 16, x); }
        { float x[4]; ld4(zr + ZC_CK + lane * 4, x); float ss = (x[0] * x[0] + x[1] * x[1]) + (x[2] * x[2] + x[3] * x[3]);
          ss += shx<1>(ss); ss += shx<2>(ss); ss += shx<4>(ss); ss += shx<8>(ss); ss += shx<16>(ss);
          const float rstd = 1.0f / sqrtf(ss * (1.0f / 128.0f) + EPS); const int lh = lane & 31;
#pragma unroll
          for (int e = 0; e < 4; ++e) x[e] = x[e] * rstd * P.in[I_CKN][l * 128 + lh * 4 + e];
          if (!lat) *(f32x4*)(out + O_CK + po * 256 + lane * 4) = (f32x4){x[0], x[1], x[2], x[3]};
          else { const int q = lh >> 3, pos = q < 2 ? prow : pcol, fb = (lh & 7) * 4; const bool second = q & 1;
#pragma unroll
              for (int e = 0; e < 4; ++e) { const float xp = shx<8>(x[e]); const float cs = tab[TB_C128 + pos * 32 + fb + e], sn = tab[TB_S128 + pos * 32 + fb + e];
                  x[e] = second ? x[e] * cs + xp * sn : x[e] * cs - xp * sn; } }
          st4(zr + ZC_CK + lane * 4, x); }
        if (!lat) { float x[4]; ld4(zr + ZC_CV + lane * 4, x); *(f32x4*)(out + O_CV + po * 256 + lane * 4) = (f32x4){x[0], x[1], x[2], x[3]}; }
        {   const int lv = lane & 3, pos = lv < 2 ? prow : pcol; const bool second = lv & 1;
            if (lat) {
#pragma unroll
                for (int w = 0; w < 2; ++w) { bf16_t* p = zr + (w == 0 ? ZC_DQ : ZC_DK) + lane * 16; float x[16]; ld16(p, x);
#pragma unroll
                    for (int e = 0; e < 16; ++e) { const float xp = shx<1>(x[e]); const float cs = tab[TB_C64 + pos * 16 + e], sn = tab[TB_S64 + pos * 16 + e];
                        x[e] = second ? x[e] * cs + xp * sn : x[e] * cs - xp * sn; }
                    st16(p, x); }
            } else { float x[16]; ld16(zr + ZC_DK + lane * 16, x); st16f(out + O_DK + po * 1024 + lane * 16, x); } }
        if (!lat) { float x[16]; ld16(zr + ZC_DV + lane * 16, x); st16f(out + O_DV + po * 1024 + lane * 16, x);
            ld16(zr + ZC_AK + lane * 16, x); st16f(out + O_AK + po * 1024 + lane * 16, x);
            ld16(zr + ZC_AV + lane * 16, x); st16f(out + O_AV + po * 1024 + lane * 16, x); }
    }
}

__device__ __forceinline__ void ph_qbrope(const Params& P) {
    PH_IDS();
    bf16_t* QB = (bf16_t*)(P.ws + WS_QB); const float* tab = (const float*)(P.ws + WS_TAB);
    for (int i = gw; i < NL; i += NGW) {
        const int lb = i >> 11, t = i & 2047, r = NP + lb * LKV + t, prow = t >> 6, pcol = t & 63;
        const int hd = lane >> 3, lh = lane & 7, pos = lh < 4 ? prow : pcol, fb = (lh & 1) * 8; const bool second = lh & 2;
        bf16_t* p = QB + (size_t)r * LDQB + hd * 192 + 128 + lh * 8;
        const u32x4 w = *(const u32x4*)p; float x[8] = {bflo(w.x), bfhi(w.x), bflo(w.y), bfhi(w.y), bflo(w.z), bfhi(w.z), bflo(w.w), bfhi(w.w)};
#pragma unroll
        for (int e = 0; e < 8; ++e) { const float xp = shx<2>(x[e]); const float cs = tab[TB_C64 + pos * 16 + fb + e], sn = tab[TB_S64 + pos * 16 + fb + e];
            x[e] = second ? x[e] * cs + xp * sn : x[e] * cs - xp * sn; }
        u32x4 o; o.x = pk2(x[0], x[1]); o.y = pk2(x[2], x[3]); o.z = pk2(x[4], x[5]); o.w = pk2(x[6], x[7]); *(u32x4*)p = o;
    }
}

__device__ __forceinline__ void ph_merge(const Params& P, int l) {
    PH_IDS();
    const bf16_t* Z = (const bf16_t*)(P.ws + WS_Z); const bf16_t* OB = (const bf16_t*)(P.ws + WS_OB); bf16_t* Y = (bf16_t*)(P.ws + WS_Y);
    const float* tab = (const float*)(P.ws + WS_TAB); const float lam = tab[TB_LAM + 2 * l], omli = 1.0f - tab[TB_LAM + 2 * l + 1];
    for (int tok = gw; tok < NTOK; tok += NGW) {
        const bf16_t* zr = Z + (size_t)kvrow_of_tok(tok) * LDZ; const bf16_t* ob = OB + (size_t)tok * LDO; bf16_t* yr = Y + (size_t)tok * DM;
#pragma unroll
        for (int j = 0; j < 6; ++j) { const int col = (lane + 64 * j) * 8, grp = col >> 10, gc = (grp == 0 ? ZC_AZ : grp == 1 ? ZC_BZ : ZC_CZ) + (col & 1023);
            const u32x4 o = *(const u32x4*)(ob + col), g = *(const u32x4*)(zr + gc);
            u32x4 y; y.x = pk2(bflo(o.x) * silu_f(bflo(g.x)), bfhi(o.x) * silu_f(bfhi(g.x))); y.y = pk2(bflo(o.y) * silu_f(bflo(g.y)), bfhi(o.y) * silu_f(bfhi(g.y)));
            y.z = pk2(bflo(o.z) * silu_f(bflo(g.z)), bfhi(o.z) * silu_f(bfhi(g.z))); y.w = pk2(bflo(o.w) * silu_f(bflo(g.w)), bfhi(o.w) * silu_f(bfhi(g.w)));
            *(u32x4*)(yr + col) = y; }
        { const int hd = lane >> 3, lh = lane & 7; float o1[16], o2[16], gz[16];
          ld16(ob + 3072 + hd * 256 + lh * 16, o1); ld16(ob + 3072 + hd * 256 + 128 + lh * 16, o2); ld16(zr + ZC_DZ + hd * 128 + lh * 16, gz);
          float ss = 0.f;
#pragma unroll
          for (int e = 0; e < 16; ++e) { o1[e] = o1[e] - lam * o2[e]; ss += o1[e] * o1[e]; }
          ss += shx<1>(ss); ss += shx<2>(ss); ss += shx<4>(ss);
          const float rstd = 1.0f / sqrtf(ss * (1.0f / 128.0f) + EPS);
#pragma unroll
          for (int e = 0; e < 16; ++e) o1[e] = o1[e] * rstd * P.in[I_SUBLN][l * 128 + lh * 16 + e] * omli * silu_f(gz[e]);
          st16(yr + 3072 + hd * 128 + lh * 16, o1); }
    }
}

__device__ __forceinline__ void ph_final(const Params& P) {
    PH_IDS();
    const float* X = (const float*)(P.ws + WS_X); const float* g = P.in[I_FNG];
    for (int tok = gw; tok < NTOK; tok += NGW) {
        const float* xr = X + (size_t)tok * DM; f32x4 x[16]; float ss = 0.f;
#pragma unroll
        for (int j = 0; j < 16; ++j) { x[j] = *(const f32x4*)(xr + (j * 64 + lane) * 4); ss += (x[j][0] * x[j][0] + x[j][1] * x[j][1]) + (x[j][2] * x[j][2] + x[j][3] * x[j][3]); }
        const float rstd = 1.0f / sqrtf(wave_sum(ss) * (1.0f / DM) + EPS);
        float* orow = P.out + (size_t)tok * DM;
#pragma unroll
        for (int j = 0; j < 16; ++j) { const int c = (j * 64 + lane) * 4; *(f32x4*)(orow + c) = (x[j] * rstd) * *(const f32x4*)(g + c); }
    }
}

constexpr int N_PHASES = 18;
__global__ void __launch_bounds__(NTHR, 2) fwd_kernel(Params P) {
    extern __shared__ __attribute__((aligned(16))) unsigned char lds_raw[];
    LAS unsigned char* lds = (LAS unsigned char*)lds_raw;
    volatile LAS unsigned* MISC = (volatile LAS unsigned*)(lds + MISC_OFF);
    const int tid = threadIdx.x;
    const int G = gridDim.x;
    unsigned char* ws = P.ws;
    unsigned* ctl = (unsigned*)(ws + WS_CTL);
    if (tid < 32) MISC[tid] = 0u;
    __syncthreads();
    XcdBarrier bar; bar.bar = ctl + CW_BAR; bar.x = 0; bar.st = nullptr;
    if (MK_MODE == 0) bar = xcd_barrier_post(ctl + CW_BAR, MISC + 8);
    const int lo = P.ph_lo, hi = P.ph_hi;
#ifndef PH_MASK
#define PH_MASK 0x3ffffu
#endif
#define IN(k) (((PH_MASK >> (k)) & 1u) && lo <= (k) && (k) < hi)
#define SEAM(k) do { if (IN(k) && IN((k) + 1)) xcd_barrier(bar); } while (0)
    if (IN(0)) { ph_prologue(P, lds); }
    SEAM(0);
    for (int l = 0; l < DEPTH; ++l) {
        const int pb = 1 + 8 * l;
        if (IN(pb + 0)) ph_norm(P, l);
        SEAM(pb + 0);
        if (IN(pb + 1)) {
            pg8::Gemm g{(const bf16_t*)(ws + WS_H), (const bf16_t*)(ws + WS_BT1 + l * BT1_L), NTOK, LDZ, DM, DM, DM}; pg8::StaticOrder S; S.init(NTOK, LDZ, G, (int)blockIdx.x);
            pg8::EpiBf16 E{(bf16_t*)(ws + WS_Z), LDZ, 1};
            pg8::gemm_phase<pg8::EpiBf16, pg8::StaticOrder>(lds, g, S, E);
        }
        SEAM(pb + 1);
        if (IN(pb + 2)) ph_post(P, l);
        SEAM(pb + 2);
        if (IN(pb + 3)) {
            { pg8::Gemm g{(const bf16_t*)(ws + WS_Z) + ZC_BCQ, (const bf16_t*)(ws + WS_BUQ + l * BUQ_L), NKV, 1536, 768, LDZ, 768}; pg8::StaticOrder S; S.init(NKV, 1536, G, (int)blockIdx.x);
              pg8::EpiBf16 E{(bf16_t*)(ws + WS_QB), LDQB, 0};
              pg8::gemm_phase<pg8::EpiBf16, pg8::StaticOrder>(lds, g, S, E); }
            { pg8::Gemm g{(const bf16_t*)(ws + WS_Z) + ZC_BCKV, (const bf16_t*)(ws + WS_BUKV + l * BUKV_L), NKV, 2048, 512, LDZ, 512}; pg8::StaticOrder S; S.init(NKV, 2048, G, G - 1 - (int)blockIdx.x);
              pg8::EpiBf16 E{(bf16_t*)(ws + WS_KVB), LDKVB, 0};
              pg8::gemm_phase<pg8::EpiBf16, pg8::StaticOrder>(lds, g, S, E); }
        }
        SEAM(pb + 3);
        if (IN(pb + 4)) ph_qbrope(P);
        SEAM(pb + 4);
        if (IN(pb + 5)) {
#if !NAIVE_ATTN
            for (int rnd = 0; rnd < 2; ++rnd) {
#define ATT_SECT(sect, DKV, MSK) do { const int nu_ = attn_nunits(sect, rnd); unsigned* qc_ = ctl + CW_Q + 64 * ((l * 2 + rnd) * 4 + sect); \
                for (;;) { if (tid == 0) MISC[16] = atomicAdd(qc_, 1u); __syncthreads(); const int idx_ = (int)MISC[16]; __syncthreads(); if (idx_ >= nu_) break; \
                    const AttnUnit U = make_unit(sect, rnd, idx_, l, (bf16_t*)(ws + WS_Z), (bf16_t*)(ws + WS_QB), (bf16_t*)(ws + WS_KVB), (bf16_t*)(ws + WS_OB), P.in[I_RPB]); \
                    att::attn_body<DKV, MSK>(U, (char*)lds_raw); } } while (0)
#ifndef SECT_MASK
#define SECT_MASK 15
#endif
                if (SECT_MASK & 1) ATT_SECT(0, 192, false);
                if (SECT_MASK & 2) ATT_SECT(1, 128, false);
                if (SECT_MASK & 4) ATT_SECT(2, 64, false);
                if ((SECT_MASK & 8) && rnd == 0) ATT_SECT(3, 128, true);
#undef ATT_SECT
            }
#endif
        }
        SEAM(pb + 5);
        if (IN(pb + 6)) ph_merge(P, l);
        SEAM(pb + 6);
        if (IN(pb + 7)) {
            pg8::Gemm g{(const bf16_t*)(ws + WS_Y), (const bf16_t*)(ws + WS_BT2 + l * BT2_L), NTOK, DM, DM, DM, DM}; pg8::StaticOrder S; S.init(NTOK, DM, G, (int)blockIdx.x);
            const float* xp = l == 0 ? P.in[I_XP] : (const float*)(ws + WS_X); const float* xl = l == 0 ? P.in[I_XS] : (const float*)(ws + WS_X) + (size_t)NP * DM;
            pg8::EpiRes E{xp, xl, (float*)(ws + WS_X), (const float*)(ws + WS_CTL + CTL_MOD) + (size_t)l * 5 * 12288 + 8192};
            pg8::gemm_phase<pg8::EpiRes, pg8::StaticOrder>(lds, g, S, E);
        }
        SEAM(pb + 7);
    }
    if (IN(17)) ph_final(P);
#undef IN
#undef SEAM
}

#if NAIVE_ATTN
__global__ void __launch_bounds__(NTHR) naive_attn_kernel(Params P, int l, int sect, int rnd) {
    extern __shared__ __attribute__((aligned(16))) unsigned char lds_raw[];
    LAS float* sc_all = (LAS float*)lds_raw; LAS float* q_all = sc_all + 8 * 2304;
    unsigned char* ws = P.ws;
    const AttnUnit U = make_unit(sect, rnd, (int)blockIdx.x, l, (bf16_t*)(ws + WS_Z), (bf16_t*)(ws + WS_QB), (bf16_t*)(ws + WS_KVB), (bf16_t*)(ws + WS_OB), P.in[I_RPB]);
    naive_unit(U, sect == 0 ? 192 : sect == 2 ? 64 : 128, sc_all, q_all);
}
#endif

extern "C" void kernel_launch(void* const* d_in, const int* in_sizes, int n_in, void* d_out, int out_size, void* d_ws, size_t ws_size, hipStream_t stream) {
    static int grid = 0;
    if (grid == 0) {
        if (n_in != 30 || (size_t)out_size != O_END || ws_size < WS_END) { fprintf(stderr, "kernel_launch: shape mismatch: n_in %d out %d ws %zu (need %zu)\n", n_in, out_size, ws_size, (size_t)WS_END); grid = -1; return; }
        int dev = 0, cus = 0, per_cu = 0;
        if (hipGetDevice(&dev) != hipSuccess || hipDeviceGetAttribute(&cus, hipDeviceAttributeMultiprocessorCount, dev) != hipSuccess) { fprintf(stderr, "kernel_launch: device query failed\n"); grid = -1; return; }
        if (hipFuncSetAttribute((const void*)fwd_kernel, hipFuncAttributeMaxDynamicSharedMemorySize, LDS_BYTES) != hipSuccess) { fprintf(stderr, "kernel_launch: hipFuncSetAttribute failed\n"); grid = -1; return; }
#if NAIVE_ATTN
        if (hipFuncSetAttribute((const void*)naive_attn_kernel, hipFuncAttributeMaxDynamicSharedMemorySize, 81920) != hipSuccess) { fprintf(stderr, "kernel_launch: hipFuncSetAttribute (naive) failed\n"); grid = -1; return; }
#endif
        if (hipOccupancyMaxActiveBlocksPerMultiprocessor(&per_cu, (const void*)fwd_kernel, NTHR, LDS_BYTES) != hipSuccess || per_cu < 1)
            fprintf(stderr, "kernel_launch: note: occupancy query reports %d workgroups per CU\n", per_cu);
        (void)hipGetLastError();
        grid = cus;
    }
    if (grid < 0) return;
    if (hipMemsetAsync((char*)d_ws + WS_CTL, 0, CTL_BYTES, stream) != hipSuccess) { fprintf(stderr, "kernel_launch: memset failed\n"); return; }
    Params p{};
    for (int i = 0; i < 30; ++i) p.in[i] = (const float*)d_in[i];
    p.out = (float*)d_out; p.ws = (unsigned char*)d_ws;
#if MK_MODE == 0
    p.ph_lo = 0; p.ph_hi = N_PHASES;
    hipLaunchKernelGGL(fwd_kernel, dim3(grid), dim3(NTHR), LDS_BYTES, stream, p);
#else
    for (int ph = 0; ph < N_PHASES; ++ph) {
#if NAIVE_ATTN
        if (ph >= 1 && ph <= 16 && ((ph - 1) & 7) == 5) { const int l = (ph - 1) >> 3;
            for (int rnd = 0; rnd < 2; ++rnd) for (int sect = 0; sect < 4; ++sect) { const int nu = attn_nunits(sect, rnd); if (nu > 0) hipLaunchKernelGGL(naive_attn_kernel, dim3(nu), dim3(NTHR), 81920, stream, p, l, sect, rnd); }
            continue; }
#endif
        p.ph_lo = ph; p.ph_hi = ph + 1;
        hipLaunchKernelGGL(fwd_kernel, dim3(grid), dim3(NTHR), LDS_BYTES, stream, p);
    }
#endif
    const hipError_t le = hipPeekAtLastError();
    if (le != hipSuccess) fprintf(stderr, "kernel_launch: launch failed: %s\n", hipGetErrorName(le));
}
```

Before: 4.946 ms.

## Fuse qb-rope, merge and gating into attention; restructure GEMM pipeline

Removes the separate q-rope and merge phases, cutting the phase count from 18 to 14. Rotary on the B-group queries is now applied inside attention, and the attention epilogue applies the gate (and the differential-attention subln/lambda combine via paired waves) directly into the Y buffer. The GEMM main loop is reordered to issue both B-fragment loads and two MFMA groups per barrier pair, with fewer barriers, and adds an aligned epilogue barrier. The goal is fewer grid-wide barriers and less intermediate traffic through the O buffer. The cost is more complex attention kernels and different LDS usage. The naive attention path is dropped and duplicate-phase timing probes are added.

```diff
diff --git a/kernel.hip b/kernel.hip
--- a/kernel.hip
+++ b/kernel.hip
@@ -5,8 +5,8 @@
 #ifndef MK_MODE
 #define MK_MODE 0
 #endif
-#ifndef NAIVE_ATTN
-#define NAIVE_ATTN 0
+#ifndef PROBE_DUP
+#define PROBE_DUP 0
 #endif
 
 #define LAS __attribute__((address_space(3)))
@@ -141,7 +141,13 @@
     }
 };
 
-template <class Epi, class Sched>
+#ifndef PG8_SP2
+#define PG8_SP2 true
+#endif
+#ifndef PG8_ALIGN
+#define PG8_ALIGN true
+#endif
+template <class Epi, class Sched, bool ALIGN_EPI = PG8_ALIGN, bool SP2 = PG8_SP2>
 __device__ __forceinline__ void gemm_phase(LAS unsigned char* lds, const Gemm g, const Sched& S, const Epi& E) {
     int tid_ = threadIdx.x; asm volatile("" : "+v"(tid_));
     const int tid = tid_, wid = __builtin_amdgcn_readfirstlane(tid >> 6), lane = tid & 63, wr = wid >> 2, wc = wid & 3, fr = lane & 15, fq = lane >> 4;
@@ -181,11 +187,19 @@
     bf16x8 At[4][2], B0[2][2], B1[2][2];
     const char* cA = (const char*)g.A + (size_t)cur.pm * tstepA; const char* cB = (const char*)g.Bt + (size_t)cur.pn * tstepB;
     S.a_ready(cur);
+    if constexpr (SP2) {
+        PG8_STAGE(PG8_SB(0, 0), cB, voffB); PG8_STAGE(PG8_SB(0, 1), cB + hstepB, voffB); PG8_STAGE(PG8_SA(0, 0), cA, voffA); PG8_STAGE(PG8_SA(0, 1), cA + hstepA, voffA);
+        if (wr == 1) PG8_BAR;
+        PG8_WAIT_V(2); PG8_BAR;
+        PG8_STAGE(PG8_SB(1, 0), cB + kstep, voffB); PG8_STAGE(PG8_SA(1, 0), cA + kstep, voffA); PG8_STAGE(PG8_SB(1, 1), cB + hstepB + kstep, voffB);
+        PG8_WAIT_V(6); PG8_BAR;
+    } else {
     PG8_STAGE(PG8_SB(0, 0), cB, voffB); PG8_STAGE(PG8_SA(0, 0), cA, voffA); PG8_STAGE(PG8_SB(0, 1), cB + hstepB, voffB); PG8_STAGE(PG8_SA(0, 1), cA + hstepA, voffA);
     if (wr == 1) PG8_BAR;
     PG8_WAIT_V(4); PG8_BAR;
     PG8_STAGE(PG8_SB(1, 0), cB + kstep, voffB); PG8_STAGE(PG8_SA(1, 0), cA + kstep, voffA); PG8_STAGE(PG8_SB(1, 1), cB + hstepB + kstep, voffB);
     PG8_WAIT_V(6); PG8_BAR;
+    }
     for (;;) {
         const bool has_next = S.next(ui + 1, nxt);
         const char* nA = has_next ? (const char*)g.A + (size_t)nxt.pm * tstepA : cA; const char* nB = has_next ? (const char*)g.Bt + (size_t)nxt.pn * tstepB : cB;
@@ -195,6 +209,16 @@
             const char* a2 = last ? nA : cA + (size_t)(t + 2) * kstep; const char* b2 = last ? nB : cB + (size_t)(t + 2) * kstep;
             const char* a3 = a2 + kstep; const char* b3 = b2 + kstep;
             if (last && has_next) S.a_ready(nxt);
+            if constexpr (SP2) {
+            PG8_LDB(B0, 0, 0); PG8_LDB(B1, 0, 1); PG8_SCHED; PG8_LDA(At, 0, 0); PG8_STAGE(PG8_SA(1, 1), a1 + hstepA, voffA);
+            PG8_WAIT_V(8); PG8_WAIT_L(0); PG8_BAR; PG8_MMA(0, 0, At, B0); PG8_MMA(0, 1, At, B1); PG8_BAR; PG8_SCHED;
+            PG8_LDA(At, 0, 1); PG8_STAGE(PG8_SB(0, 0), b2, voffB); PG8_STAGE(PG8_SB(0, 1), b2 + hstepB, voffB); PG8_STAGE(PG8_SA(0, 0), a2, voffA);
+            PG8_WAIT_V(8); PG8_WAIT_L(0); PG8_BAR; PG8_MMA(1, 0, At, B0); PG8_MMA(1, 1, At, B1); PG8_BAR; PG8_SCHED;
+            PG8_LDB(B0, 1, 0); PG8_LDB(B1, 1, 1); PG8_SCHED; PG8_LDA(At, 1, 0); PG8_STAGE(PG8_SA(0, 1), a2 + hstepA, voffA);
+            PG8_WAIT_V(8); PG8_WAIT_L(0); PG8_BAR; PG8_MMA(0, 0, At, B0); PG8_MMA(0, 1, At, B1); PG8_BAR; PG8_SCHED;
+            PG8_LDA(At, 1, 1); PG8_STAGE(PG8_SB(1, 0), b3, voffB); PG8_STAGE(PG8_SB(1, 1), b3 + hstepB, voffB); PG8_STAGE(PG8_SA(1, 0), a3, voffA);
+            PG8_WAIT_V(8); PG8_WAIT_L(0); PG8_BAR; PG8_MMA(1, 0, At, B0); PG8_MMA(1, 1, At, B1); PG8_BAR; PG8_SCHED;
+            } else {
             PG8_LDB(B0, 0, 0); PG8_SCHED; PG8_LDA(At, 0, 0); PG8_STAGE(PG8_SA(1, 1), a1 + hstepA, voffA);
             PG8_WAIT_L(8); PG8_BAR; PG8_WAIT_L(0); PG8_MMA(0, 0, At, B0); PG8_BAR; PG8_SCHED;
             PG8_LDB(B1, 0, 1); PG8_STAGE(PG8_SB(0, 0), b2, voffB);
@@ -211,7 +235,9 @@
             PG8_BAR; PG8_WAIT_L(0); PG8_MMA(1, 0, At, B0); PG8_BAR; PG8_SCHED;
             PG8_STAGE(PG8_SB(1, 1), b3 + hstepB, voffB);
             PG8_WAIT_V(6); PG8_BAR; PG8_MMA(1, 1, At, B1); PG8_BAR;
-        }
+            }
+        }
+        if constexpr (ALIGN_EPI) { if (wr == 0) PG8_BAR; }
         E(acc, cur, wr, wc, fr, fq); S.done(cur);
         if (!has_next) break;
 #pragma unroll
@@ -223,9 +249,10 @@
 #pragma unroll
                     for (int n = 0; n < 2; ++n) acc[a][b][m][n] = (f32x4){0.f, 0.f, 0.f, 0.f};
         cur = nxt; cA = nA; cB = nB; ++ui;
+        if constexpr (ALIGN_EPI) { if (wr == 1) PG8_BAR; }
     }
     PG8_WAIT_V(0);
-    if (wr == 0) PG8_BAR;
+    if constexpr (!ALIGN_EPI) { if (wr == 0) PG8_BAR; }
     PG8_BAR;
 #undef PG8_SA
 #undef PG8_SB
@@ -245,88 +272,50 @@
     const bf16_t* K; int ldk;
     const bf16_t* Kpe;
     const bf16_t* V; int ldv;
-    bf16_t* O;
-    int nkeys;
+    const bf16_t* G;
+    bf16_t* Y;
     int nt, ntreal, nfirst, base1, base2;
     float scale;
-    int masked;
     int tq0;
+    int ropeq;
     const float* rpb;
+    const float* tab;
+    const float* subln;
+    float lam, omli;
 };
 
 __host__ __device__ __forceinline__ int attn_nunits(int sect, int rnd) {
     if (rnd == 0) return sect == 2 ? 512 : 256;
     return sect == 0 ? 128 : sect == 1 ? 256 : sect == 2 ? 256 : 0;
 }
-__device__ __forceinline__ AttnUnit make_unit(int sect, int rnd, int idx, int l, bf16_t* z, bf16_t* qb, bf16_t* kvb, bf16_t* ob, const float* a_rpb) {
-    AttnUnit U; U.Kpe = nullptr; U.masked = 0; U.tq0 = 0; U.rpb = nullptr;
-    int tok0, kq0, kk0, h, grp;
+__device__ __forceinline__ AttnUnit make_unit(int sect, int rnd, int idx, int l, bf16_t* z, bf16_t* qb, bf16_t* kvb, bf16_t* y, const float* a_rpb, const float* tab, const float* subln) {
+    AttnUnit U; U.Kpe = nullptr; U.tq0 = 0; U.ropeq = 0; U.rpb = nullptr; U.tab = tab; U.subln = subln + l * 128; U.lam = tab[TB_LAM + 2 * l]; U.omli = 1.0f - tab[TB_LAM + 2 * l + 1];
+    int tok0, kq0, kk0, h, grp, nkeys; bool masked = false;
     if (rnd == 0) {
-        const int qblk = idx & 7; int lb;
-        if (sect == 2) { h = (idx >> 3) & 15; lb = idx >> 7; } else { h = (idx >> 3) & 7; lb = idx >> 6; }
-        tok0 = NP + lb * LSEQ + qblk * 256; kk0 = NP + lb * LKV; kq0 = kk0 + qblk * 256; U.nkeys = LKV;
+        int lb, qoff;
+        if (sect == 2) { const int q16 = idx & 15; h = (idx >> 4) & 7; lb = idx >> 7; qoff = q16 * 128; } else { const int qblk = idx & 7; h = (idx >> 3) & 7; lb = idx >> 6; qoff = qblk * 256; }
+        tok0 = NP + lb * LSEQ + qoff; kk0 = NP + lb * LKV; kq0 = kk0 + qoff; nkeys = LKV; U.tq0 = qoff;
         grp = sect == 0 ? 1 : sect == 1 ? 2 : sect == 2 ? 3 : 0;
-        if (sect == 3) { U.masked = 1; U.tq0 = qblk * 256; U.rpb = a_rpb + (size_t)(l * 8 + h) * 465; }
+        if (sect == 0) U.ropeq = 1;
+        if (sect == 3) { masked = true; U.rpb = a_rpb + (size_t)(l * 8 + h) * 465; }
     } else {
-        int pb;
-        if (sect == 2) { h = idx & 15; pb = idx >> 4; grp = 3; }
+        int pb, qoff = 0;
+        if (sect == 2) { qoff = (idx & 1) * 128; h = (idx >> 1) & 7; pb = idx >> 4; grp = 3; }
         else if (sect == 0) { h = idx & 7; pb = idx >> 3; grp = 1; }
         else { const int i2 = idx & 127; h = i2 & 7; pb = i2 >> 3; grp = idx < 128 ? 2 : 0; }
-        tok0 = pb * 256; kk0 = tok0; kq0 = tok0; U.nkeys = PSEQ;
-    }
-    const bf16_t* zq = z + (size_t)kq0 * LDZ; const bf16_t* zk = z + (size_t)kk0 * LDZ;
-    if (grp == 0) { U.Q = zq + ZC_AQ + h * 128; U.ldq = LDZ; U.K = zk + ZC_AK + h * 128; U.ldk = LDZ; U.V = zk + ZC_AV + h * 128; U.ldv = LDZ; U.scale = 0.08838834764831845f; U.O = ob + (size_t)tok0 * LDO + h * 128; }
+        kk0 = pb * 256; tok0 = kk0 + qoff; kq0 = tok0; nkeys = PSEQ;
+    }
+    const bf16_t* zq = z + (size_t)kq0 * LDZ; const bf16_t* zk = z + (size_t)kk0 * LDZ; bf16_t* yq = y + (size_t)tok0 * DM;
+    if (grp == 0) { U.Q = zq + ZC_AQ + h * 128; U.ldq = LDZ; U.K = zk + ZC_AK + h * 128; U.ldk = LDZ; U.V = zk + ZC_AV + h * 128; U.ldv = LDZ; U.scale = 0.08838834764831845f; U.G = zq + ZC_AZ + h * 128; U.Y = yq + h * 128; }
     else if (grp == 1) { U.Q = qb + (size_t)kq0 * LDQB + h * 192; U.ldq = LDQB; U.K = kvb + (size_t)kk0 * LDKVB + h * 256; U.ldk = LDKVB; U.Kpe = zk + ZC_BKPE; U.V = kvb + (size_t)kk0 * LDKVB + h * 256 + 128; U.ldv = LDKVB;
-        U.scale = 0.07216878364870323f; U.O = ob + (size_t)tok0 * LDO + 1024 + h * 128; }
-    else if (grp == 2) { U.Q = zq + ZC_CQ + h * 128; U.ldq = LDZ; U.K = zk + ZC_CK + (h >> 2) * 128; U.ldk = LDZ; U.V = zk + ZC_CV + (h >> 2) * 128; U.ldv = LDZ; U.scale = 0.08838834764831845f; U.O = ob + (size_t)tok0 * LDO + 2048 + h * 128; }
-    else { U.Q = zq + ZC_DQ + h * 64; U.ldq = LDZ; U.K = zk + ZC_DK + h * 64; U.ldk = LDZ; U.V = zk + ZC_DV + (h >> 1) * 128; U.ldv = LDZ; U.scale = 0.125f; U.O = ob + (size_t)tok0 * LDO + 3072 + h * 128; }
-    if (U.masked) {
+        U.scale = 0.07216878364870323f; U.G = zq + ZC_BZ + h * 128; U.Y = yq + 1024 + h * 128; }
+    else if (grp == 2) { U.Q = zq + ZC_CQ + h * 128; U.ldq = LDZ; U.K = zk + ZC_CK + (h >> 2) * 128; U.ldk = LDZ; U.V = zk + ZC_CV + (h >> 2) * 128; U.ldv = LDZ; U.scale = 0.08838834764831845f; U.G = zq + ZC_CZ + h * 128; U.Y = yq + 2048 + h * 128; }
+    else { U.Q = zq + ZC_DQ + h * 128; U.ldq = LDZ; U.K = zk + ZC_DK + h * 128; U.ldk = LDZ; U.V = zk + ZC_DV + h * 128; U.ldv = LDZ; U.scale = 0.125f; U.G = zq + ZC_DZ + h * 128; U.Y = yq + 3072 + h * 128; }
+    if (masked) {
         const int r0 = U.tq0 >> 6; int lo = r0 - 4; lo = lo < 0 ? 0 : (lo > 24 ? 24 : lo); int hs = r0 + 3 - 4; hs = hs < 0 ? 0 : (hs > 24 ? 24 : hs); const int hiR = hs + 7;
         U.ntreal = 4 + (hiR - lo + 1); U.nt = (U.ntreal + 1) & ~1; U.nfirst = 4; U.base1 = 32; U.base2 = lo;
-    } else { U.nt = U.nkeys / 64; U.ntreal = U.nt; U.nfirst = U.nt; U.base1 = 0; U.base2 = 0; }
+    } else { U.nt = nkeys / 64; U.ntreal = U.nt; U.nfirst = U.nt; U.base1 = 0; U.base2 = 0; }
     return U;
-}
-
-__device__ __forceinline__ void naive_unit(const AttnUnit& U, int DK, LAS float* sc_all, LAS float* q_all) {
-    const int wid = threadIdx.x >> 6, lane = threadIdx.x & 63;
-    LAS float* sc = sc_all + wid * 2304; LAS float* qf = q_all + wid * 192;
-    const int nkeys = U.nkeys;
-    for (int rr = 0; rr < 32; ++rr) {
-        const int row = wid * 32 + rr;
-        const bf16_t* qp = U.Q + (size_t)row * U.ldq;
-        for (int d = lane; d < DK; d += 64) qf[d] = bf2f(qp[d]);
-        LDS_WAIT(); asm volatile("" ::: "memory");
-        float mx = -3e38f;
-        const int t = U.tq0 + row, qr = t >> 6, qc = t & 63;
-        int srw = qr - 4; srw = srw < 0 ? 0 : (srw > 24 ? 24 : srw); int scw = qc - 8; scw = scw < 0 ? 0 : (scw > 48 ? 48 : scw);
-        for (int k0 = 0; k0 < nkeys; k0 += 64) {
-            const int k = k0 + lane; const bf16_t* kp = U.K + (size_t)k * U.ldk; float dot = 0.f;
-            const int d1 = DK < 128 ? DK : 128;
-            for (int d = 0; d < d1; d += 8) { const u32x4 w = *(const u32x4*)(kp + d);
-                dot += bflo(w.x) * qf[d] + bfhi(w.x) * qf[d + 1] + bflo(w.y) * qf[d + 2] + bfhi(w.y) * qf[d + 3] + bflo(w.z) * qf[d + 4] + bfhi(w.z) * qf[d + 5] + bflo(w.w) * qf[d + 6] + bfhi(w.w) * qf[d + 7]; }
-            if (DK == 192) { const bf16_t* kp2 = U.Kpe + (size_t)k * LDZ;
-                for (int d = 0; d < 64; d += 8) { const u32x4 w = *(const u32x4*)(kp2 + d); const int e = 128 + d;
-                    dot += bflo(w.x) * qf[e] + bfhi(w.x) * qf[e + 1] + bflo(w.y) * qf[e + 2] + bfhi(w.y) * qf[e + 3] + bflo(w.z) * qf[e + 4] + bfhi(w.z) * qf[e + 5] + bflo(w.w) * qf[e + 6] + bfhi(w.w) * qf[e + 7]; } }
-            float s = dot * U.scale;
-            if (U.masked && k < LSEQ) { const int kr = k >> 6, kc = k & 63;
-                const bool ok = kr >= srw && kr < srw + 8 && kc >= scw && kc < scw + 16;
-                int dc = kc - qc; dc = dc < -15 ? -15 : (dc > 15 ? 15 : dc); dc += 15; const int dr = kr - qr + 7;
-                const float b = U.rpb[ok ? dr * 31 + dc : 0];
-                s = ok ? s + b : -3e38f; }
-            sc[k] = s; mx = fmaxf(mx, s);
-        }
-        mx = wave_max(mx);
-        LDS_WAIT(); asm volatile("" ::: "memory");
-        float sum = 0.f;
-        for (int k = lane; k < nkeys; k += 64) { const float s = sc[k]; const float p = s > -1e37f ? __expf(s - mx) : 0.f; sc[k] = p; sum += p; }
-        sum = wave_sum(sum);
-        LDS_WAIT(); asm volatile("" ::: "memory");
-        const float inv = 1.0f / sum;
-        float a0 = 0.f, a1 = 0.f;
-        for (int k = 0; k < nkeys; ++k) { const float p = sc[k]; const bf16_t* vp = U.V + (size_t)k * U.ldv; a0 += p * bf2f(vp[lane]); a1 += p * bf2f(vp[64 + lane]); }
-        bf16_t* op = U.O + (size_t)row * LDO; op[lane] = (bf16_t)f2bf(a0 * inv); op[64 + lane] = (bf16_t)f2bf(a1 * inv);
-        LDS_WAIT(); asm volatile("" ::: "memory");
-    }
 }
 
 namespace att {
@@ -369,16 +358,26 @@
     PK4(p0, 0, pa0); PK4(p0, 8, pa1); PK4(p1, 0, pa2); PK4(p1, 8, pa3);
 #undef PK4
 }
-template <int DK> __device__ __forceinline__ int kswz(int row, int colB) { return row * (DK * 2) + (colB ^ ((row & 7) << 4)); }
-template <int DK> __device__ __forceinline__ void qkt(f32x16& p0, f32x16& p1, const char* Ks, const bf16x8* qr, const char* qlds, int r32, int hi) {
+template <int KW> __device__ __forceinline__ int kswz(int row, int colB) { return row * (KW * 2) + (colB ^ ((row & 7) << 4)); }
+template <int DQ, int KW> __device__ __forceinline__ void qkt(f32x16& p0, f32x16& p1, const char* Ks, const bf16x8* qr, const char* qlds, int r32, int hi, int cofs) {
     p0 = f32x16{}; p1 = f32x16{};
 #pragma unroll
-    for (int d0 = 0; d0 < DK / 16; ++d0) { const int cb = (d0 * 16 + hi * 8) * 2;
-        const bf16x8 b0 = *reinterpret_cast<const bf16x8*>(Ks + kswz<DK>(r32, cb));
-        const bf16x8 b1 = *reinterpret_cast<const bf16x8*>(Ks + kswz<DK>(32 + r32, cb));
+    for (int d0 = 0; d0 < DQ / 16; ++d0) { const int cb = cofs + (d0 * 16 + hi * 8) * 2;
+        const bf16x8 b0 = *reinterpret_cast<const bf16x8*>(Ks + kswz<KW>(r32, cb));
+        const bf16x8 b1 = *reinterpret_cast<const bf16x8*>(Ks + kswz<KW>(32 + r32, cb));
         bf16x8 q; if (d0 < 8) q = qr[d0]; else q = *reinterpret_cast<const bf16x8*>(qlds + (d0 - 8) * 8192);
         p0 = __builtin_amdgcn_mfma_f32_32x32x16_bf16(b0, q, p0, 0, 0, 0);
         p1 = __builtin_amdgcn_mfma_f32_32x32x16_bf16(b1, q, p1, 0, 0, 0); }
+}
+__device__ __forceinline__ void rope_pair(bf16x8& a, bf16x8& b, const float* tc, const float* ts) {
+    const f32x4 c0 = *(const f32x4*)tc, c1 = *(const f32x4*)(tc + 4), s0 = *(const f32x4*)ts, s1 = *(const f32x4*)(ts + 4);
+    const float cs[8] = {c0[0], c0[1], c0[2], c0[3], c1[0], c1[1], c1[2], c1[3]}, sn[8] = {s0[0], s0[1], s0[2], s0[3], s1[0], s1[1], s1[2], s1[3]};
+    u32x4 ua = *reinterpret_cast<u32x4*>(&a), ub = *reinterpret_cast<u32x4*>(&b), oa, ob;
+#pragma unroll
+    for (int w = 0; w < 4; ++w) { const float x1l = bflo(ua[w]), x1h = bfhi(ua[w]), x2l = bflo(ub[w]), x2h = bfhi(ub[w]);
+        oa[w] = pk2(x1l * cs[2 * w] - x2l * sn[2 * w], x1h * cs[2 * w + 1] - x2h * sn[2 * w + 1]);
+        ob[w] = pk2(x2l * cs[2 * w] + x1l * sn[2 * w], x2h * cs[2 * w + 1] + x1h * sn[2 * w + 1]); }
+    a = *reinterpret_cast<bf16x8*>(&oa); b = *reinterpret_cast<bf16x8*>(&ob);
 }
 __device__ __forceinline__ int v_st(int k, int c) { const int kk = (k & ~0xC) | ((k & 4) << 1) | ((k & 8) >> 1); return ((kk >> 3) * 4 + (c >> 5)) * 512 + ((kk & 7) * 32 + (c & 31)) * 2; }
 __device__ __forceinline__ int v_rd_base(int lane) { return ((lane & 3) << 3) | (((lane >> 2) & 3) << 6) | (((lane >> 4) & 1) << 5) | (((lane >> 5) & 1) << 8); }
@@ -401,23 +400,31 @@
     pv_one<0>(o[0], vb, pa0, pa1, pa2, pa3); pv_one<1>(o[1], vb, pa0, pa1, pa2, pa3); pv_one<2>(o[2], vb, pa0, pa1, pa2, pa3); pv_one<3>(o[3], vb, pa0, pa1, pa2, pa3);
 }
 
-template <int DK, bool MASK>
+template <int DQ, int KW, bool MASK, bool DPAIR>
 __device__ __forceinline__ void attn_body(const AttnUnit& U, char* lds) {
-    constexpr int SHM_V = 16384, SHM_K = 64 * DK * 2, ND0 = DK / 16, NKC = DK / 64, CPR = DK / 8, SD = 1;
+    constexpr int SHM_V = 16384, SHM_K = 64 * KW * 2, ND0 = DQ / 16, NKC = KW / 64, CPR = KW / 8, SD = 1;
     int tid_ = threadIdx.x; asm volatile("" : "+v"(tid_));
     const int tid = tid_, wid = __builtin_amdgcn_readfirstlane(tid >> 6), lane = tid & 63, r32 = lane & 31, hi = lane >> 5;
+    const int sub = DPAIR ? (wid >> 2) : 0, rowbase = DPAIR ? (wid & 3) * 32 : wid * 32, cofs = sub * 128;
     char* V_lds = lds; char* K_lds = lds + 2 * SHM_V;
-    float* wsf = (float*)(lds + 2 * SHM_V + 2 * SHM_K) + wid * 64; float* li_l = wsf; float* al_l = wsf + 32;
-    float* rpb_l = (float*)(lds + 2 * SHM_V + 2 * SHM_K + 2048);
+    constexpr int WSF_OFF = 122880, RPB_OFF = WSF_OFF + 2048, QL_OFF = 2 * SHM_V + 2 * SHM_K;
+    constexpr int GT_ROWB = 272, GT_OFF = DPAIR ? 65536 : 0, GCH = DPAIR ? 4 : 8;
+    float* wsf = (float*)(lds + WSF_OFF) + wid * 64; float* li_l = wsf; float* al_l = wsf + 32;
+    float* rpb_l = (float*)(lds + RPB_OFF);
     const float Cc = U.scale * 1.4426950408889634f, thr_raw = THR / U.scale;
     constexpr int NQR = ND0 < 8 ? ND0 : 8;
-    const char* qlds = lds + 2 * SHM_V + 2 * SHM_K + 4096 + tid * 16;
+    const char* qlds = lds + QL_OFF + tid * 16;
     float m_reg = -1e30f, l_reg = 0; f32x16 o[4] = {}; bf16x8 qr[NQR];
-    { const bf16_t* Qw = U.Q + (long)(wid * 32 + r32) * U.ldq + hi * 8;
+    { const bf16_t* Qw = U.Q + (long)(rowbase + r32) * U.ldq + sub * 64 + hi * 8;
 #pragma unroll
       for (int d0 = 0; d0 < NQR; ++d0) qr[d0] = *reinterpret_cast<const bf16x8*>(Qw + d0 * 16);
-#pragma unroll
-      for (int d0 = 8; d0 < ND0; ++d0) *(bf16x8*)(lds + 2 * SHM_V + 2 * SHM_K + 4096 + tid * 16 + (d0 - 8) * 8192) = *reinterpret_cast<const bf16x8*>(Qw + d0 * 16); }
+      if constexpr (DQ == 192) {
+          bf16x8 q8 = *reinterpret_cast<const bf16x8*>(Qw + 128), q9 = *reinterpret_cast<const bf16x8*>(Qw + 144), q10 = *reinterpret_cast<const bf16x8*>(Qw + 160), q11 = *reinterpret_cast<const bf16x8*>(Qw + 176);
+          if (U.ropeq) { const int t = U.tq0 + rowbase + r32, prow = t >> 6, pcol = t & 63;
+              rope_pair(q8, q9, U.tab + TB_C64 + prow * 16 + hi * 8, U.tab + TB_S64 + prow * 16 + hi * 8);
+              rope_pair(q10, q11, U.tab + TB_C64 + pcol * 16 + hi * 8, U.tab + TB_S64 + pcol * 16 + hi * 8); }
+          char* qw = lds + QL_OFF + tid * 16;
+          *(bf16x8*)(qw) = q8; *(bf16x8*)(qw + 8192) = q9; *(bf16x8*)(qw + 16384) = q10; *(bf16x8*)(qw + 24576) = q11; } }
     int qrw = 0, srw = 0, qc = 0; unsigned vm0 = 0, vm1 = 0;
     if constexpr (MASK) {
         qrw = (U.tq0 >> 6) + (wid >> 1); srw = qrw - 4; srw = srw < 0 ? 0 : (srw > 24 ? 24 : srw);
@@ -432,9 +439,9 @@
     int ko[NKC], kst[NKC]; bool kpe[NKC];
 #pragma unroll
     for (int i = 0; i < NKC; ++i) { const int c = tid + i * 512, row = c / CPR, cc = c % CPR;
-        kpe[i] = (DK == 192 && cc >= 16);
+        kpe[i] = (KW == 192 && cc >= 16);
         ko[i] = kpe[i] ? row * LDZ + (cc - 16) * 8 : row * U.ldk + cc * 8;
-        kst[i] = kswz<DK>(row, cc * 16); }
+        kst[i] = kswz<KW>(row, cc * 16); }
     const int ktsn = 64 * U.ldk, ktsp = 64 * LDZ;
     const int vb0 = (int)(uintptr_t)V_lds + v_rd_base(lane);
     struct Slot { bf16x8 vs0, vs1, ks[NKC]; } sl[SD];
@@ -455,35 +462,79 @@
     f32x16 pA0, pA1, pB0, pB1; float mnA, mnB, alA, alB; bf16x8 pa0, pa1, pa2, pa3; const int NT = U.nt;
     constexpr int SE = 0, SO = SD - 1;
     SLOAD(SE, 0); asm volatile("s_waitcnt vmcnt(0)" ::: "memory"); SWRITE(0, SE); __syncthreads();
-    qkt<DK>(pA0, pA1, K_lds, qr, qlds, r32, hi); MASKB(pA0, pA1, 0); partialSM(pA0, pA1, m_reg, mnA, alA, Cc, thr_raw);
+    qkt<DQ, KW>(pA0, pA1, K_lds, qr, qlds, r32, hi, cofs); MASKB(pA0, pA1, 0); partialSM(pA0, pA1, m_reg, mnA, alA, Cc, thr_raw);
     SLOAD(SO, 1); if constexpr (SD == 2) { if (2 < NT) SLOAD(SE, 2); }
     SWAIT(); SWRITE(1, SO); __syncthreads();
     for (int j = 1; j + 1 < NT; j += 2) {
-        SBAR(); qkt<DK>(pB0, pB1, K_lds + SHM_K, qr, qlds, r32, hi);
+        SBAR(); qkt<DQ, KW>(pB0, pB1, K_lds + SHM_K, qr, qlds, r32, hi, cofs);
         finishSM(pA0, pA1, alA, l_reg, pa0, pa1, pa2, pa3); SBAR();
         SLOAD(SO, j + SD); SBAR();
         pv_d0(o, vb0, pa0, pa1, pa2, pa3); MASKB(pB0, pB1, j); partialSM(pB0, pB1, m_reg, mnB, alB, Cc, thr_raw);
         __syncthreads(); SWAIT(); SWRITE(0, SE);
         RESC(alB); __syncthreads();
-        SBAR(); qkt<DK>(pA0, pA1, K_lds, qr, qlds, r32, hi);
+        SBAR(); qkt<DQ, KW>(pA0, pA1, K_lds, qr, qlds, r32, hi, cofs);
         finishSM(pB0, pB1, alB, l_reg, pa0, pa1, pa2, pa3); SBAR();
         if (SD == 1 || j + 3 < NT) SLOAD(SE, j + 1 + SD); SBAR();
         pv_d0(o, vb0 + SHM_V, pa0, pa1, pa2, pa3); MASKB(pA0, pA1, j + 1); partialSM(pA0, pA1, m_reg, mnA, alA, Cc, thr_raw);
         __syncthreads(); SWAIT(); SWRITE(1, SO);
         RESC(alA); __syncthreads();
     }
-    SBAR(); qkt<DK>(pB0, pB1, K_lds + SHM_K, qr, qlds, r32, hi);
+    const int g_off = (tid >> 4) * LDZ + (tid & 15) * 8, t_off = GT_OFF + (tid >> 4) * GT_ROWB + (tid & 15) * 16;
+    bf16x8 gch[GCH];
+#pragma unroll
+    for (int i = 0; i < 4; ++i) gch[i] = *reinterpret_cast<const bf16x8*>(U.G + (g_off + i * 32 * LDZ));
+    SBAR(); qkt<DQ, KW>(pB0, pB1, K_lds + SHM_K, qr, qlds, r32, hi, cofs);
     finishSM(pA0, pA1, alA, l_reg, pa0, pa1, pa2, pa3); SBAR();
     pv_d0(o, vb0, pa0, pa1, pa2, pa3); MASKB(pB0, pB1, NT - 1); partialSM(pB0, pB1, m_reg, mnB, alB, Cc, thr_raw);
     __syncthreads(); RESC(alB);
     finishSM(pB0, pB1, alB, l_reg, pa0, pa1, pa2, pa3); SBAR();
     pv_d0(o, vb0 + SHM_V, pa0, pa1, pa2, pa3);
+#pragma unroll
+    for (int i = 4; i < GCH; ++i) gch[i] = *reinterpret_cast<const bf16x8*>(U.G + (g_off + i * 32 * LDZ));
     if (hi == 0) li_l[r32] = l_reg; asm volatile("s_waitcnt lgkmcnt(0)" ::: "memory");
-    bf16_t* Ow = U.O + (long)(wid * 32) * LDO;
-#pragma unroll
-    for (int r = 0; r < 16; ++r) { const int orow = crow(r, hi); const float rl = __builtin_amdgcn_rcpf(li_l[orow]);
-#pragma unroll
-        for (int d0 = 0; d0 < 4; ++d0) Ow[(long)orow * LDO + d0 * 32 + r32] = (bf16_t)f2bf(o[d0][r] * rl); }
+#pragma unroll
+    for (int r = 0; r < 16; ++r) { const float rl = __builtin_amdgcn_rcpf(li_l[crow(r, hi)]);
+#pragma unroll
+        for (int d0 = 0; d0 < 4; ++d0) o[d0][r] *= rl; }
+    __syncthreads();
+    char* tl = lds + (rowbase * GT_ROWB + GT_OFF + r32 * 2);
+    if constexpr (!DPAIR) {
+#pragma unroll
+        for (int i = 0; i < GCH; ++i) *(bf16x8*)(lds + t_off + i * 32 * GT_ROWB) = gch[i];
+        __syncthreads();
+#pragma unroll
+        for (int r = 0; r < 16; ++r) { char* tr = tl + crow(r, hi) * GT_ROWB;
+#pragma unroll
+            for (int d0 = 0; d0 < 4; ++d0) { unsigned short* p = (unsigned short*)(tr + d0 * 64); const float g = bf2f(*p); *p = (unsigned short)f2bf(o[d0][r] * silu_f(g)); } }
+    } else {
+        float* xch = (float*)lds + ((wid & 3) * 64 + lane);
+        if (sub == 1) {
+#pragma unroll
+            for (int d0 = 0; d0 < 4; ++d0)
+#pragma unroll
+                for (int r = 0; r < 16; ++r) xch[(d0 * 16 + r) * 256] = o[d0][r];
+        }
+#pragma unroll
+        for (int i = 0; i < GCH; ++i) *(bf16x8*)(lds + t_off + i * 32 * GT_ROWB) = gch[i];
+        __syncthreads();
+        if (sub == 0) {
+            const float lam = U.lam; float gl[4];
+#pragma unroll
+            for (int d0 = 0; d0 < 4; ++d0) gl[d0] = U.subln[d0 * 32 + r32] * U.omli;
+#pragma unroll
+            for (int r = 0; r < 16; ++r) { float ss = 0.f;
+#pragma unroll
+                for (int d0 = 0; d0 < 4; ++d0) { const float od = o[d0][r] - lam * xch[(d0 * 16 + r) * 256]; o[d0][r] = od; ss += od * od; }
+                ss += shx<1>(ss); ss += shx<2>(ss); ss += shx<4>(ss); ss += shx<8>(ss); ss += shx<16>(ss);
+                const float rstd = 1.0f / sqrtf(ss * (1.0f / 128.0f) + EPS); char* tr = tl + crow(r, hi) * GT_ROWB;
+#pragma unroll
+                for (int d0 = 0; d0 < 4; ++d0) { unsigned short* p = (unsigned short*)(tr + d0 * 64); const float g = bf2f(*p); *p = (unsigned short)f2bf(o[d0][r] * rstd * gl[d0] * silu_f(g)); } }
+        }
+    }
+    __syncthreads();
+    { bf16_t* yb = U.Y + ((tid >> 4) * DM + (tid & 15) * 8);
+#pragma unroll
+      for (int i = 0; i < GCH; ++i) *reinterpret_cast<bf16x8*>(yb + i * 32 * DM) = *(const bf16x8*)(lds + t_off + i * 32 * GT_ROWB); }
     __syncthreads();
 #undef KT_OF
 #undef SLOAD
@@ -559,23 +610,29 @@
 enum { I_XP = 0, I_XS, I_CAK, I_CAV, I_CBCKV, I_CBKPE, I_CCK, I_CCV, I_CDK, I_CDV, I_C, I_CCTX, I_NORMG, I_WADA, I_BADA, I_WIN, I_WOUT, I_RPB, I_BQN, I_WUQ, I_BKVN, I_WUKV,
        I_CQN, I_CKN, I_LQ1, I_LK1, I_LQ2, I_LK2, I_SUBLN, I_FNG };
 
-__device__ __forceinline__ void transpose_item(const float* __restrict__ W, int ldw, int k0, int nsrc0, bf16_t* __restrict__ WT, int K, int ndst0, LAS float* scr, int lane) {
-#pragma unroll 8
-    for (int i = 0; i < 32; ++i) { const int kk = 2 * i + (lane >> 5); scr[kk * 33 + (lane & 31)] = W[(size_t)(k0 + kk) * ldw + nsrc0 + (lane & 31)]; }
+__device__ __forceinline__ void transpose_item(const float* __restrict__ W, int ldw, int k0, int nsrc0, bf16_t* __restrict__ WT, int K, int ndst0, LAS unsigned* scr, int lane) {
+    const int kk = lane >> 4, n4 = (lane & 15) * 4;
+    const float* src = W + (size_t)(k0 + 2 * kk) * ldw + nsrc0 + n4;
+    f32x4 a[8], b[8];
+#pragma unroll
+    for (int i = 0; i < 8; ++i) { a[i] = *(const f32x4*)(src + (size_t)(8 * i) * ldw); b[i] = *(const f32x4*)(src + (size_t)(8 * i + 1) * ldw); }
+#pragma unroll
+    for (int i = 0; i < 8; ++i) { u32x4 w; w.x = pk2(a[i][0], b[i][0]); w.y = pk2(a[i][1], b[i][1]); w.z = pk2(a[i][2], b[i][2]); w.w = pk2(a[i][3], b[i][3]);
+        *(LAS u32x4*)(scr + (i * 4 + kk) * 68 + n4) = w; }
     LDS_WAIT(); asm volatile("" ::: "memory");
-    const int c = lane & 7;
-#pragma unroll
-    for (int j = 0; j < 4; ++j) { const int n = (lane >> 3) + 8 * j; const LAS float* s = scr + (8 * c) * 33 + n;
-        u32x4 o; o.x = pk2(s[0 * 33], s[1 * 33]); o.y = pk2(s[2 * 33], s[3 * 33]); o.z = pk2(s[4 * 33], s[5 * 33]); o.w = pk2(s[6 * 33], s[7 * 33]);
-        *(u32x4*)(WT + (size_t)(ndst0 + n) * K + k0 + 8 * c) = o; }
+    const int kp4 = (lane & 7) * 4;
+#pragma unroll
+    for (int j = 0; j < 8; ++j) { const int n = (lane >> 3) + 8 * j; const LAS unsigned* sp = scr + kp4 * 68 + n;
+        u32x4 o; o.x = sp[0]; o.y = sp[68]; o.z = sp[136]; o.w = sp[204];
+        *(u32x4*)(WT + (size_t)(ndst0 + n) * K + k0 + kp4 * 2) = o; }
     LDS_WAIT(); asm volatile("" ::: "memory");
 }
 
+#define PH_WS() unsigned char* ws = P.ws; asm volatile("" : "+s"(ws))
 #define PH_IDS() int tid_ = threadIdx.x; asm volatile("" : "+v"(tid_)); const int lane = tid_ & 63, wave = __builtin_amdgcn_readfirstlane(tid_ >> 6), NGW = gridDim.x * NWAVES, gw = blockIdx.x * NWAVES + wave; (void)wave
-__device__ __forceinline__ void ph_prologue(const Params& P, LAS unsigned char* lds) {
-    PH_IDS();
-    unsigned char* ws = P.ws;
-    for (int it = gw; it < 2048; it += NGW) {
+__device__ __forceinline__ void ph_prologue(const Params& P, LAS unsigned char* lds, bool gemv) {
+    PH_IDS(); PH_WS();
+    if (gemv) for (int it = gw; it < 2048; it += NGW) {
         const int l = it >> 10, dch = (it >> 4) & 63, cb = it & 15;
         const float* W = P.in[I_WADA] + (size_t)l * DM * 12288 + (size_t)(dch * 64) * 12288 + cb * 768 + lane * 4;
         f32x4 acc[5][3];
@@ -583,7 +640,7 @@
         for (int v = 0; v < 5; ++v)
 #pragma unroll
             for (int j = 0; j < 3; ++j) acc[v][j] = (f32x4){0.f, 0.f, 0.f, 0.f};
-#pragma unroll 2
+#pragma unroll 4
         for (int r = 0; r < 64; ++r) {
             const int d = dch * 64 + r;
             float s[5]; s[0] = silu_f(P.in[I_CCTX][d]);
@@ -615,18 +672,18 @@
             if (lane == 0) { tab[TB_LAM + 2 * l] = expf(d1) - expf(d2) + lam_init; tab[TB_LAM + 2 * l + 1] = lam_init; }
         }
     }
-    LAS float* scr = (LAS float*)(lds + wave * 16384);
-    constexpr int IT_IN = 64 * 410, IT_OUT = 64 * 128, IT_UQ = 12 * 48, IT_UKV = 8 * 64, IT_PAD = 192, IT_L = IT_IN + IT_OUT + IT_UQ + IT_UKV + IT_PAD;
+    LAS unsigned* scr = (LAS unsigned*)(lds + wave * 16384);
+    constexpr int IT_IN = 64 * 205, IT_OUT = 64 * 64, IT_UQ = 12 * 24, IT_UKV = 8 * 32, IT_PAD = 192, IT_L = IT_IN + IT_OUT + IT_UQ + IT_UKV + IT_PAD;
     for (int it = gw; it < 2 * IT_L; it += NGW) {
         const int l = it / IT_L; int r = it - l * IT_L;
-        if (r < IT_IN) { const int kb = r / 410, nb = r - kb * 410, nn = nb * 32; const int ns = nn < 5376 ? nn : (nn < 13056 ? nn + 64 : nn - 13056 + 5376);
+        if (r < IT_IN) { const int kb = r / 205, nb = r - kb * 205, nn = nb * 64; const int ns = nn < 5376 ? nn : (nn < 13056 ? nn + 64 : nn - 13056 + 5376);
             transpose_item(P.in[I_WIN] + (size_t)l * DM * INC, INC, kb * 64, ns, (bf16_t*)(ws + WS_BT1 + l * BT1_L), DM, nn, scr, lane); continue; }
         r -= IT_IN;
-        if (r < IT_OUT) { const int kb = r >> 7, nb = r & 127; transpose_item(P.in[I_WOUT] + (size_t)l * DM * DM, DM, kb * 64, nb * 32, (bf16_t*)(ws + WS_BT2 + l * BT2_L), DM, nb * 32, scr, lane); continue; }
+        if (r < IT_OUT) { const int kb = r >> 6, nb = r & 63; transpose_item(P.in[I_WOUT] + (size_t)l * DM * DM, DM, kb * 64, nb * 64, (bf16_t*)(ws + WS_BT2 + l * BT2_L), DM, nb * 64, scr, lane); continue; }
         r -= IT_OUT;
-        if (r < IT_UQ) { const int kb = r / 48, nb = r - kb * 48; transpose_item(P.in[I_WUQ] + (size_t)l * 768 * 1536, 1536, kb * 64, nb * 32, (bf16_t*)(ws + WS_BUQ + l * BUQ_L), 768, nb * 32, scr, lane); continue; }
+        if (r < IT_UQ) { const int kb = r / 24, nb = r - kb * 24; transpose_item(P.in[I_WUQ] + (size_t)l * 768 * 1536, 1536, kb * 64, nb * 64, (bf16_t*)(ws + WS_BUQ + l * BUQ_L), 768, nb * 64, scr, lane); continue; }
         r -= IT_UQ;
-        if (r < IT_UKV) { const int kb = r >> 6, nb = r & 63; transpose_item(P.in[I_WUKV] + (size_t)l * 512 * 2048, 2048, kb * 64, nb * 32, (bf16_t*)(ws + WS_BUKV + l * BUKV_L), 512, nb * 32, scr, lane); continue; }
+        if (r < IT_UKV) { const int kb = r >> 5, nb = r & 31; transpose_item(P.in[I_WUKV] + (size_t)l * 512 * 2048, 2048, kb * 64, nb * 64, (bf16_t*)(ws + WS_BUKV + l * BUKV_L), 512, nb * 64, scr, lane); continue; }
         r -= IT_UKV;
         { u32x4* p = (u32x4*)((bf16_t*)(ws + WS_BT1 + l * BT1_L) + (size_t)(INC + r) * DM) + lane;
 #pragma unroll
@@ -636,11 +693,12 @@
 
 __device__ __forceinline__ void ph_norm(const Params& P, int l) {
     PH_IDS();
-    const float* mod = (const float*)(P.ws + WS_CTL + CTL_MOD) + (size_t)l * 5 * 12288;
+    PH_WS();
+    const float* mod = (const float*)(ws + WS_CTL + CTL_MOD) + (size_t)l * 5 * 12288;
     const float* g = P.in[I_NORMG] + (size_t)l * DM;
-    bf16_t* H = (bf16_t*)(P.ws + WS_H);
+    bf16_t* H = (bf16_t*)(ws + WS_H);
     for (int tok = gw; tok < NTOK; tok += NGW) {
-        const float* xr = l == 0 ? (tok < NP ? P.in[I_XP] + (size_t)tok * DM : P.in[I_XS] + (size_t)(tok - NP) * DM) : (const float*)(P.ws + WS_X) + (size_t)tok * DM;
+        const float* xr = l == 0 ? (tok < NP ? P.in[I_XP] + (size_t)tok * DM : P.in[I_XS] + (size_t)(tok - NP) * DM) : (const float*)(ws + WS_X) + (size_t)tok * DM;
         const int v = tok < NP ? 0 : 1 + ((tok - NP) >> 11);
         const float* mv = mod + (size_t)v * 12288;
         f32x4 x[16]; float ss = 0.f;
@@ -672,8 +730,9 @@
 
 __device__ __forceinline__ void ph_post(const Params& P, int l) {
     PH_IDS();
-    bf16_t* Z = (bf16_t*)(P.ws + WS_Z);
-    const float* tab = (const float*)(P.ws + WS_TAB);
+    PH_WS();
+    bf16_t* Z = (bf16_t*)(ws + WS_Z);
+    const float* tab = (const float*)(ws + WS_TAB);
     float* out = P.out;
     for (int r = gw; r < NKV; r += NGW) {
         bf16_t* zr = Z + (size_t)r * LDZ;
@@ -754,49 +813,10 @@
     }
 }
 
-__device__ __forceinline__ void ph_qbrope(const Params& P) {
-    PH_IDS();
-    bf16_t* QB = (bf16_t*)(P.ws + WS_QB); const float* tab = (const float*)(P.ws + WS_TAB);
-    for (int i = gw; i < NL; i += NGW) {
-        const int lb = i >> 11, t = i & 2047, r = NP + lb * LKV + t, prow = t >> 6, pcol = t & 63;
-        const int hd = lane >> 3, lh = lane & 7, pos = lh < 4 ? prow : pcol, fb = (lh & 1) * 8; const bool second = lh & 2;
-        bf16_t* p = QB + (size_t)r * LDQB + hd * 192 + 128 + lh * 8;
-        const u32x4 w = *(const u32x4*)p; float x[8] = {bflo(w.x), bfhi(w.x), bflo(w.y), bfhi(w.y), bflo(w.z), bfhi(w.z), bflo(w.w), bfhi(w.w)};
-#pragma unroll
-        for (int e = 0; e < 8; ++e) { const float xp = shx<2>(x[e]); const float cs = tab[TB_C64 + pos * 16 + fb + e], sn = tab[TB_S64 + pos * 16 + fb + e];
-            x[e] = second ? x[e] * cs + xp * sn : x[e] * cs - xp * sn; }
-        u32x4 o; o.x = pk2(x[0], x[1]); o.y = pk2(x[2], x[3]); o.z = pk2(x[4], x[5]); o.w = pk2(x[6], x[7]); *(u32x4*)p = o;
-    }
-}
-
-__device__ __forceinline__ void ph_merge(const Params& P, int l) {
-    PH_IDS();
-    const bf16_t* Z = (const bf16_t*)(P.ws + WS_Z); const bf16_t* OB = (const bf16_t*)(P.ws + WS_OB); bf16_t* Y = (bf16_t*)(P.ws + WS_Y);
-    const float* tab = (const float*)(P.ws + WS_TAB); const float lam = tab[TB_LAM + 2 * l], omli = 1.0f - tab[TB_LAM + 2 * l + 1];
-    for (int tok = gw; tok < NTOK; tok += NGW) {
-        const bf16_t* zr = Z + (size_t)kvrow_of_tok(tok) * LDZ; const bf16_t* ob = OB + (size_t)tok * LDO; bf16_t* yr = Y + (size_t)tok * DM;
-#pragma unroll
-        for (int j = 0; j < 6; ++j) { const int col = (lane + 64 * j) * 8, grp = col >> 10, gc = (grp == 0 ? ZC_AZ : grp == 1 ? ZC_BZ : ZC_CZ) + (col & 1023);
-            const u32x4 o = *(const u32x4*)(ob + col), g = *(const u32x4*)(zr + gc);
-            u32x4 y; y.x = pk2(bflo(o.x) * silu_f(bflo(g.x)), bfhi(o.x) * silu_f(bfhi(g.x))); y.y = pk2(bflo(o.y) * silu_f(bflo(g.y)), bfhi(o.y) * silu_f(bfhi(g.y)));
-            y.z = pk2(bflo(o.z) * silu_f(bflo(g.z)), bfhi(o.z) * silu_f(bfhi(g.z))); y.w = pk2(bflo(o.w) * silu_f(bflo(g.w)), bfhi(o.w) * silu_f(bfhi(g.w)));
-            *(u32x4*)(yr + col) = y; }
-        { const int hd = lane >> 3, lh = lane & 7; float o1[16], o2[16], gz[16];
-          ld16(ob + 3072 + hd * 256 + lh * 16, o1); ld16(ob + 3072 + hd * 256 + 128 + lh * 16, o2); ld16(zr + ZC_DZ + hd * 128 + lh * 16, gz);
-          float ss = 0.f;
-#pragma unroll
-          for (int e = 0; e < 16; ++e) { o1[e] = o1[e] - lam * o2[e]; ss += o1[e] * o1[e]; }
-          ss += shx<1>(ss); ss += shx<2>(ss); ss += shx<4>(ss);
-          const float rstd = 1.0f / sqrtf(ss * (1.0f / 128.0f) + EPS);
-#pragma unroll
-          for (int e = 0; e < 16; ++e) o1[e] = o1[e] * rstd * P.in[I_SUBLN][l * 128 + lh * 16 + e] * omli * silu_f(gz[e]);
-          st16(yr + 3072 + hd * 128 + lh * 16, o1); }
-    }
-}
-
 __device__ __forceinline__ void ph_final(const Params& P) {
     PH_IDS();
-    const float* X = (const float*)(P.ws + WS_X); const float* g = P.in[I_FNG];
+    PH_WS();
+    const float* X = (const float*)(ws + WS_X); const float* g = P.in[I_FNG];
     for (int tok = gw; tok < NTOK; tok += NGW) {
         const float* xr = X + (size_t)tok * DM; f32x4 x[16]; float ss = 0.f;
 #pragma unroll
@@ -808,32 +828,32 @@
     }
 }
 
-constexpr int N_PHASES = 18;
+constexpr int N_PHASES = 14;
 __global__ void __launch_bounds__(NTHR, 2) fwd_kernel(Params P) {
     extern __shared__ __attribute__((aligned(16))) unsigned char lds_raw[];
     LAS unsigned char* lds = (LAS unsigned char*)lds_raw;
     volatile LAS unsigned* MISC = (volatile LAS unsigned*)(lds + MISC_OFF);
     const int tid = threadIdx.x;
     const int G = gridDim.x;
-    unsigned char* ws = P.ws;
-    unsigned* ctl = (unsigned*)(ws + WS_CTL);
+    unsigned* ctl = (unsigned*)(P.ws + WS_CTL);
     if (tid < 32) MISC[tid] = 0u;
     __syncthreads();
     XcdBarrier bar; bar.bar = ctl + CW_BAR; bar.x = 0; bar.st = nullptr;
     if (MK_MODE == 0) bar = xcd_barrier_post(ctl + CW_BAR, MISC + 8);
     const int lo = P.ph_lo, hi = P.ph_hi;
 #ifndef PH_MASK
-#define PH_MASK 0x3ffffu
+#define PH_MASK 0x3fffu
 #endif
 #define IN(k) (((PH_MASK >> (k)) & 1u) && lo <= (k) && (k) < hi)
 #define SEAM(k) do { if (IN(k) && IN((k) + 1)) xcd_barrier(bar); } while (0)
-    if (IN(0)) { ph_prologue(P, lds); }
+    if (IN(0)) { ph_prologue(P, lds, true); if (PROBE_DUP & 256) ph_prologue(P, lds, false); }
     SEAM(0);
     for (int l = 0; l < DEPTH; ++l) {
-        const int pb = 1 + 8 * l;
-        if (IN(pb + 0)) ph_norm(P, l);
+        const int pb = 1 + 6 * l;
+        if (IN(pb + 0)) { ph_norm(P, l); if (PROBE_DUP & 512) ph_norm(P, l); }
         SEAM(pb + 0);
-        if (IN(pb + 1)) {
+        for (int rep_ = 0; rep_ < ((PROBE_DUP & 2) ? 2 : 1); ++rep_)
+        if (IN(pb + 1)) { PH_WS();
             pg8::Gemm g{(const bf16_t*)(ws + WS_H), (const bf16_t*)(ws + WS_BT1 + l * BT1_L), NTOK, LDZ, DM, DM, DM}; pg8::StaticOrder S; S.init(NTOK, LDZ, G, (int)blockIdx.x);
             pg8::EpiBf16 E{(bf16_t*)(ws + WS_Z), LDZ, 1};
             pg8::gemm_phase<pg8::EpiBf16, pg8::StaticOrder>(lds, g, S, E);
@@ -841,7 +861,8 @@
         SEAM(pb + 1);
         if (IN(pb + 2)) ph_post(P, l);
         SEAM(pb + 2);
-        if (IN(pb + 3)) {
+        for (int rep_ = 0; rep_ < ((PROBE_DUP & 8) ? 2 : 1); ++rep_)
+        if (IN(pb + 3)) { PH_WS();
             { pg8::Gemm g{(const bf16_t*)(ws + WS_Z) + ZC_BCQ, (const bf16_t*)(ws + WS_BUQ + l * BUQ_L), NKV, 1536, 768, LDZ, 768}; pg8::StaticOrder S; S.init(NKV, 1536, G, (int)blockIdx.x);
               pg8::EpiBf16 E{(bf16_t*)(ws + WS_QB), LDQB, 0};
               pg8::gemm_phase<pg8::EpiBf16, pg8::StaticOrder>(lds, g, S, E); }
@@ -850,51 +871,36 @@
               pg8::gemm_phase<pg8::EpiBf16, pg8::StaticOrder>(lds, g, S, E); }
         }
         SEAM(pb + 3);
-        if (IN(pb + 4)) ph_qbrope(P);
-        SEAM(pb + 4);
-        if (IN(pb + 5)) {
-#if !NAIVE_ATTN
-            for (int rnd = 0; rnd < 2; ++rnd) {
-#define ATT_SECT(sect, DKV, MSK) do { const int nu_ = attn_nunits(sect, rnd); unsigned* qc_ = ctl + CW_Q + 64 * ((l * 2 + rnd) * 4 + sect); \
+        if (IN(pb + 4)) { PH_WS();
+            for (int rnd = 0; rnd < ((PROBE_DUP & 32) ? 4 : 2); ++rnd) {
+#define ATT_SECT(sect, DQV, KWV, MSK, DPR) do { const int nu_ = attn_nunits(sect, rnd & 1); unsigned* qc_ = ctl + CW_Q + 64 * ((l * 4 + rnd) * 4 + sect); \
                 for (;;) { if (tid == 0) MISC[16] = atomicAdd(qc_, 1u); __syncthreads(); const int idx_ = (int)MISC[16]; __syncthreads(); if (idx_ >= nu_) break; \
-                    const AttnUnit U = make_unit(sect, rnd, idx_, l, (bf16_t*)(ws + WS_Z), (bf16_t*)(ws + WS_QB), (bf16_t*)(ws + WS_KVB), (bf16_t*)(ws + WS_OB), P.in[I_RPB]); \
-                    att::attn_body<DKV, MSK>(U, (char*)lds_raw); } } while (0)
+                    const AttnUnit U = make_unit(sect, rnd & 1, idx_, l, (bf16_t*)(ws + WS_Z), (bf16_t*)(ws + WS_QB), (bf16_t*)(ws + WS_KVB), (bf16_t*)(ws + WS_Y), P.in[I_RPB], (const float*)(ws + WS_TAB), P.in[I_SUBLN]); \
+                    att::attn_body<DQV, KWV, MSK, DPR>(U, (char*)lds_raw); } } while (0)
 #ifndef SECT_MASK
 #define SECT_MASK 15
 #endif
-                if (SECT_MASK & 1) ATT_SECT(0, 192, false);
-                if (SECT_MASK & 2) ATT_SECT(1, 128, false);
-                if (SECT_MASK & 4) ATT_SECT(2, 64, false);
-                if ((SECT_MASK & 8) && rnd == 0) ATT_SECT(3, 128, true);
+                if (SECT_MASK & 1) ATT_SECT(0, 192, 192, false, false);
+                if (SECT_MASK & 2) ATT_SECT(1, 128, 128, false, false);
+                if (SECT_MASK & 4) ATT_SECT(2, 64, 128, false, true);
+                if ((SECT_MASK & 8) && (rnd & 1) == 0) ATT_SECT(3, 128, 128, true, false);
 #undef ATT_SECT
             }
-#endif
-        }
-        SEAM(pb + 5);
-        if (IN(pb + 6)) ph_merge(P, l);
-        SEAM(pb + 6);
-        if (IN(pb + 7)) {
+        }
+        SEAM(pb + 4);
+        for (int rep_ = 0; rep_ < (((PROBE_DUP & 64) && l == 0) ? 3 : 1); ++rep_)
+        if (IN(pb + 5)) { PH_WS();
             pg8::Gemm g{(const bf16_t*)(ws + WS_Y), (const bf16_t*)(ws + WS_BT2 + l * BT2_L), NTOK, DM, DM, DM, DM}; pg8::StaticOrder S; S.init(NTOK, DM, G, (int)blockIdx.x);
             const float* xp = l == 0 ? P.in[I_XP] : (const float*)(ws + WS_X); const float* xl = l == 0 ? P.in[I_XS] : (const float*)(ws + WS_X) + (size_t)NP * DM;
             pg8::EpiRes E{xp, xl, (float*)(ws + WS_X), (const float*)(ws + WS_CTL + CTL_MOD) + (size_t)l * 5 * 12288 + 8192};
             pg8::gemm_phase<pg8::EpiRes, pg8::StaticOrder>(lds, g, S, E);
         }
-        SEAM(pb + 7);
-    }
-    if (IN(17)) ph_final(P);
+        SEAM(pb + 5);
+    }
+    if (IN(13)) { ph_final(P); if (PROBE_DUP & 2048) ph_final(P); }
 #undef IN
 #undef SEAM
 }
-
-#if NAIVE_ATTN
-__global__ void __launch_bounds__(NTHR) naive_attn_kernel(Params P, int l, int sect, int rnd) {
-    extern __shared__ __attribute__((aligned(16))) unsigned char lds_raw[];
-    LAS float* sc_all = (LAS float*)lds_raw; LAS float* q_all = sc_all + 8 * 2304;
-    unsigned char* ws = P.ws;
-    const AttnUnit U = make_unit(sect, rnd, (int)blockIdx.x, l, (bf16_t*)(ws + WS_Z), (bf16_t*)(ws + WS_QB), (bf16_t*)(ws + WS_KVB), (bf16_t*)(ws + WS_OB), P.in[I_RPB]);
-    naive_unit(U, sect == 0 ? 192 : sect == 2 ? 64 : 128, sc_all, q_all);
-}
-#endif
 
 extern "C" void kernel_launch(void* const* d_in, const int* in_sizes, int n_in, void* d_out, int out_size, void* d_ws, size_t ws_size, hipStream_t stream) {
     static int grid = 0;
@@ -903,9 +909,6 @@
         int dev = 0, cus = 0, per_cu = 0;
         if (hipGetDevice(&dev) != hipSuccess || hipDeviceGetAttribute(&cus, hipDeviceAttributeMultiprocessorCount, dev) != hipSuccess) { fprintf(stderr, "kernel_launch: device query failed\n"); grid = -1; return; }
         if (hipFuncSetAttribute((const void*)fwd_kernel, hipFuncAttributeMaxDynamicSharedMemorySize, LDS_BYTES) != hipSuccess) { fprintf(stderr, "kernel_launch: hipFuncSetAttribute failed\n"); grid = -1; return; }
-#if NAIVE_ATTN
-        if (hipFuncSetAttribute((const void*)naive_attn_kernel, hipFuncAttributeMaxDynamicSharedMemorySize, 81920) != hipSuccess) { fprintf(stderr, "kernel_launch: hipFuncSetAttribute (naive) failed\n"); grid = -1; return; }
-#endif
         if (hipOccupancyMaxActiveBlocksPerMultiprocessor(&per_cu, (const void*)fwd_kernel, NTHR, LDS_BYTES) != hipSuccess || per_cu < 1)
             fprintf(stderr, "kernel_launch: note: occupancy query reports %d workgroups per CU\n", per_cu);
         (void)hipGetLastError();
@@ -921,11 +924,6 @@
     hipLaunchKernelGGL(fwd_kernel, dim3(grid), dim3(NTHR), LDS_BYTES, stream, p);
 #else
     for (int ph = 0; ph < N_PHASES; ++ph) {
-#if NAIVE_ATTN
-        if (ph >= 1 && ph <= 16 && ((ph - 1) & 7) == 5) { const int l = (ph - 1) >> 3;
-            for (int rnd = 0; rnd < 2; ++rnd) for (int sect = 0; sect < 4; ++sect) { const int nu = attn_nunits(sect, rnd); if (nu > 0) hipLaunchKernelGGL(naive_attn_kernel, dim3(nu), dim3(NTHR), 81920, stream, p, l, sect, rnd); }
-            continue; }
-#endif
         p.ph_lo = ph; p.ph_hi = ph + 1;
         hipLaunchKernelGGL(fwd_kernel, dim3(grid), dim3(NTHR), LDS_BYTES, stream, p);
     }
```

Result: faster. 4.835 ms (-2.2%).
